# Kernel optimization log

Measured on AMD Instinct MI355X. Metric: run time of the kernel, lower is better.

## Reference

```python
"""Two-layer interleaved hybrid decoder trunk (causal).

Layer i uses token mixer (i mod 2): mixer 0 = grouped S5 diagonal complex state-space layer
(ZOH discretisation, associative scan over positions, Re(C.state) + D*u, GELU + full GLU);
mixer 1 = sliding-window (128) grouped-query attention with rotary positions and learned
per-head attention sinks, computed in banded 128-query blocks. Every mixer and every SwiGLU
channel mixer is wrapped in sandwich RMSNorm (pre-norm on the input, post-norm on the output,
post-norm output added to the residual).

Inputs: x (BATCH, SEQ, D_MODEL) float32, positions (BATCH, SEQ) int32, plus weights.
Output: (BATCH, SEQ, D_MODEL).
"""
import math
import jax, jax.numpy as jnp
from jax import lax

D_MODEL = 4096
BATCH = 4
SEQ = 4096
DEPTH = 2

N_MIXERS = 2
N_S5_LAYERS = (DEPTH + 1) // 2
N_ATTN_LAYERS = DEPTH // 2

S5_GROUP = 16
S5_GROUPS = D_MODEL // S5_GROUP
S5_STATE = 64
DT_MIN = 1e-3
DT_MAX = 1e-1

HEAD_DIM = 64
N_Q_HEADS = D_MODEL // HEAD_DIM
N_KV_HEADS = 8
Q_PER_KV = N_Q_HEADS // N_KV_HEADS
WINDOW = 128
BLOCK = 128
ROPE_THETA = 10000.0
Q_WIDTH = N_Q_HEADS * HEAD_DIM
KV_WIDTH = N_KV_HEADS * HEAD_DIM

D_FF = -(-8 * D_MODEL // (3 * 256)) * 256

EPS = 1e-6


def rms_norm(x, g):
    xf = x.astype(jnp.float32)
    y = xf * lax.rsqrt(jnp.mean(xf * xf, axis=-1, keepdims=True) + EPS)
    return (y * g.astype(jnp.float32)).astype(x.dtype)


def s5_mixer(h, lam_re, lam_im, log_step, b_re, b_im, c_re, c_im, d_skip,
             w_out1, b_out1, w_out2, b_out2):
    f32 = jnp.float32
    bsz, seq, _ = h.shape
    hf = h.astype(f32)
    u = hf.reshape(bsz, seq, S5_GROUPS, S5_GROUP).astype(jnp.complex64)
    lam = lax.complex(lam_re.astype(f32), lam_im.astype(f32))
    step = jnp.exp(log_step.astype(f32))[:, None]
    lam_bar = jnp.exp(lam * step)
    b = lax.complex(b_re.astype(f32), b_im.astype(f32))
    b_bar = ((lam_bar - 1.0) / lam)[..., None] * b
    bu = jnp.einsum('gpc,blgc->blgp', b_bar, u)
    a = jnp.broadcast_to(lam_bar, bu.shape)

    def combine(left, right):
        a_l, b_l = left
        a_r, b_r = right
        return a_r * a_l, a_r * b_l + b_r

    _, states = lax.associative_scan(combine, (a, bu), axis=1)
    c = lax.complex(c_re.astype(f32), c_im.astype(f32))
    y = jnp.einsum('gcp,blgp->blgc', c, states).real.reshape(bsz, seq, D_MODEL)
    y = y + d_skip.astype(f32) * hf
    g = jax.nn.gelu(y).astype(h.dtype)
    return (g @ w_out1 + b_out1) * jax.nn.sigmoid(g @ w_out2 + b_out2)


def rope(x, positions):
    half = HEAD_DIM // 2
    inv_freq = jnp.power(ROPE_THETA, -jnp.arange(half, dtype=jnp.float32) / half)
    ang = positions.astype(jnp.float32)[..., None] * inv_freq
    cos = jnp.cos(ang)[:, :, None, :]
    sin = jnp.sin(ang)[:, :, None, :]
    xf = x.astype(jnp.float32)
    x1, x2 = xf[..., :half], xf[..., half:]
    return jnp.concatenate([x1 * cos - x2 * sin, x2 * cos + x1 * sin], axis=-1).astype(x.dtype)


def swa_mixer(h, positions, w_qkv, b_qkv, w_o, b_o, sinks):
    bsz, seq, _ = h.shape
    nblk = seq // BLOCK
    qkv = h @ w_qkv + b_qkv
    q, k, v = jnp.split(qkv, [Q_WIDTH, Q_WIDTH + KV_WIDTH], axis=-1)
    q = rope(q.reshape(bsz, seq, N_Q_HEADS, HEAD_DIM), positions)
    k = rope(k.reshape(bsz, seq, N_KV_HEADS, HEAD_DIM), positions)
    v = v.reshape(bsz, seq, N_KV_HEADS, HEAD_DIM)
    qb = q.reshape(bsz, nblk, BLOCK, N_KV_HEADS, Q_PER_KV, HEAD_DIM)

    def band(t):
        tb = t.reshape(bsz, nblk, BLOCK, N_KV_HEADS, HEAD_DIM)
        prev = jnp.pad(tb[:, :-1], ((0, 0), (1, 0), (0, 0), (0, 0), (0, 0)))
        return jnp.concatenate([prev, tb], axis=2)

    kb, vb = band(k), band(v)
    scores = jnp.einsum('bnqkgd,bnskd->bnkgqs', qb, kb).astype(jnp.float32) * (HEAD_DIM ** -0.5)
    qi = jnp.arange(BLOCK)[:, None]
    si = jnp.arange(2 * BLOCK)[None, :]
    diff = BLOCK + qi - si
    band_ok = (diff >= 0) & (diff < WINDOW)
    blk = jnp.arange(nblk)[:, None, None]
    in_seq = (blk * BLOCK - BLOCK + si[None]) >= 0
    mask = band_ok[None] & in_seq
    scores = jnp.where(mask[None, :, None, None], scores, -jnp.inf)
    sink = jnp.broadcast_to(
        sinks.astype(jnp.float32).reshape(1, 1, N_KV_HEADS, Q_PER_KV, 1, 1),
        scores.shape[:-1] + (1,))
    probs = jax.nn.softmax(jnp.concatenate([scores, sink], axis=-1), axis=-1)[..., :-1]
    out = jnp.einsum('bnkgqs,bnskd->bnqkgd', probs.astype(v.dtype), vb)
    out = out.reshape(bsz, seq, Q_WIDTH)
    return out @ w_o + b_o


def swiglu(h, w_gate, w_up, w_down):
    return (jax.nn.silu(h @ w_gate) * (h @ w_up)) @ w_down


def setup_inputs(seed: int = 0) -> dict:
    key = jax.random.key(seed)
    ks = jax.random.split(key, 32)
    f32 = jnp.float32

    def nrm(k, shape, scale):
        return jax.random.normal(k, shape, f32) * scale

    x = jax.random.normal(ks[0], (BATCH, SEQ, D_MODEL), f32)
    offsets = jax.random.randint(ks[1], (BATCH, 1), 0, 1024, dtype=jnp.int32)
    positions = (offsets + jnp.arange(SEQ, dtype=jnp.int32)[None, :]).astype(jnp.int32)

    norm_pre_mix = 1.0 + nrm(ks[2], (DEPTH, D_MODEL), 0.02)
    norm_post_mix = 1.0 + nrm(ks[3], (DEPTH, D_MODEL), 0.02)
    norm_pre_ffn = 1.0 + nrm(ks[4], (DEPTH, D_MODEL), 0.02)
    norm_post_ffn = 1.0 + nrm(ks[5], (DEPTH, D_MODEL), 0.02)

    ns = N_S5_LAYERS
    n_idx = jnp.arange(S5_STATE, dtype=f32)
    s5_lam_re = -0.5 + nrm(ks[6], (ns, S5_GROUPS, S5_STATE), 0.01)
    s5_lam_im = math.pi * n_idx + nrm(ks[7], (ns, S5_GROUPS, S5_STATE), 0.01)
    s5_log_step = jax.random.uniform(ks[8], (ns, S5_GROUPS), f32,
                                     math.log(DT_MIN), math.log(DT_MAX))
    s5_b_re = nrm(ks[9], (ns, S5_GROUPS, S5_STATE, S5_GROUP), (2 * S5_GROUP) ** -0.5)
    s5_b_im = nrm(ks[10], (ns, S5_GROUPS, S5_STATE, S5_GROUP), (2 * S5_GROUP) ** -0.5)
    s5_c_re = nrm(ks[11], (ns, S5_GROUPS, S5_GROUP, S5_STATE), (2 * S5_STATE) ** -0.5)
    s5_c_im = nrm(ks[12], (ns, S5_GROUPS, S5_GROUP, S5_STATE), (2 * S5_STATE) ** -0.5)
    s5_d = nrm(ks[13], (ns, D_MODEL), 1.0)
    s5_w_out1 = nrm(ks[14], (ns, D_MODEL, D_MODEL), D_MODEL ** -0.5)
    s5_b_out1 = nrm(ks[15], (ns, D_MODEL), 0.01)
    s5_w_out2 = nrm(ks[16], (ns, D_MODEL, D_MODEL), D_MODEL ** -0.5)
    s5_b_out2 = nrm(ks[17], (ns, D_MODEL), 0.01)

    na = N_ATTN_LAYERS
    attn_w_qkv = nrm(ks[18], (na, D_MODEL, Q_WIDTH + 2 * KV_WIDTH), D_MODEL ** -0.5)
    attn_b_qkv = nrm(ks[19], (na, Q_WIDTH + 2 * KV_WIDTH), 0.01)
    attn_w_o = nrm(ks[20], (na, Q_WIDTH, D_MODEL), Q_WIDTH ** -0.5)
    attn_b_o = nrm(ks[21], (na, D_MODEL), 0.01)
    attn_sinks = nrm(ks[22], (na, N_Q_HEADS), 0.5)

    ffn_w_gate = nrm(ks[23], (DEPTH, D_MODEL, D_FF), D_MODEL ** -0.5)
    ffn_w_up = nrm(ks[24], (DEPTH, D_MODEL, D_FF), D_MODEL ** -0.5)
    ffn_w_down = nrm(ks[25], (DEPTH, D_FF, D_MODEL), D_FF ** -0.5)

    return {
        "x": x, "positions": positions,
        "norm_pre_mix": norm_pre_mix, "norm_post_mix": norm_post_mix,
        "norm_pre_ffn": norm_pre_ffn, "norm_post_ffn": norm_post_ffn,
        "s5_lam_re": s5_lam_re, "s5_lam_im": s5_lam_im, "s5_log_step": s5_log_step,
        "s5_b_re": s5_b_re, "s5_b_im": s5_b_im, "s5_c_re": s5_c_re, "s5_c_im": s5_c_im,
        "s5_d": s5_d, "s5_w_out1": s5_w_out1, "s5_b_out1": s5_b_out1,
        "s5_w_out2": s5_w_out2, "s5_b_out2": s5_b_out2,
        "attn_w_qkv": attn_w_qkv, "attn_b_qkv": attn_b_qkv,
        "attn_w_o": attn_w_o, "attn_b_o": attn_b_o, "attn_sinks": attn_sinks,
        "ffn_w_gate": ffn_w_gate, "ffn_w_up": ffn_w_up, "ffn_w_down": ffn_w_down,
    }


def reference(x, positions, norm_pre_mix, norm_post_mix, norm_pre_ffn, norm_post_ffn,
              s5_lam_re, s5_lam_im, s5_log_step, s5_b_re, s5_b_im, s5_c_re, s5_c_im,
              s5_d, s5_w_out1, s5_b_out1, s5_w_out2, s5_b_out2,
              attn_w_qkv, attn_b_qkv, attn_w_o, attn_b_o, attn_sinks,
              ffn_w_gate, ffn_w_up, ffn_w_down):
    h = x
    for i in range(DEPTH):
        j = i // N_MIXERS
        hn = rms_norm(h, norm_pre_mix[i])
        if i % N_MIXERS == 0:
            m = s5_mixer(hn, s5_lam_re[j], s5_lam_im[j], s5_log_step[j],
                         s5_b_re[j], s5_b_im[j], s5_c_re[j], s5_c_im[j], s5_d[j],
                         s5_w_out1[j], s5_b_out1[j], s5_w_out2[j], s5_b_out2[j])
        else:
            m = swa_mixer(hn, positions, attn_w_qkv[j], attn_b_qkv[j],
                          attn_w_o[j], attn_b_o[j], attn_sinks[j])
        h = h + rms_norm(m, norm_post_mix[i])
        f = swiglu(rms_norm(h, norm_pre_ffn[i]), ffn_w_gate[i], ffn_w_up[i], ffn_w_down[i])
        h = h + rms_norm(f, norm_post_ffn[i])
    return h
```

## Files before the change

### kernel.hip

```cpp
#include <hip/hip_runtime.h>
#include <cstdio>
#include <cstdint>

namespace pg8 {
#define PG8_LAS __attribute__((address_space(3)))
typedef unsigned short bf16_t;
typedef short bf16x8 __attribute__((ext_vector_type(8)));
typedef float f32x4 __attribute__((ext_vector_type(4)));
typedef unsigned u32x4 __attribute__((ext_vector_type(4)));
constexpr int BM = 256, BK = 64, HALF = 128, HTB = HALF * BK * 2, STAGE_BYTES = 8 * HTB, NXCD = 8, WGM = 8;

__host__ __device__ __forceinline__ int lds_byte(int r, int c) { const int st = (r >> 4) * 2 + (c >> 5), rr = r & 15, cc = c & 31, ob = rr * 64 + cc * 2; return st * 1024 + (ob ^ (((ob >> 9) & 1) << 5)); }
__host__ __device__ __forceinline__ void stage_rc(int b, int& R, int& C) { const int st = b / 1024, sb = b % 1024, swz = sb ^ (((sb >> 9) & 1) << 5); R = (st >> 1) * 16 + swz / 64; C = (st & 1) * 32 + (swz % 64) / 2; }
__host__ __device__ __forceinline__ int perm32(int rho) { const int n = rho >> 4, i = rho & 15; return 8 * (i >> 2) + 4 * n + (i & 3); }

struct Unit { int pm, pn; };
struct Gemm { const bf16_t* A; const bf16_t* Bt; int M, N, K; };

struct StaticOrder {
    int nM, nN, nwg, G, c;
    __host__ __device__ void init(int M, int N, int G_, int c_) { nM = M / BM; nN = N / BM; nwg = nM * nN; G = G_; c = c_; }
    __host__ __device__ bool next(int i, Unit& u) const {
        const long L = (long)i * G + c; if (L >= nwg) return false;
        int wgid = (int)L; { const int q = nwg / NXCD, r = nwg % NXCD, xcd = wgid % NXCD, off = wgid / NXCD; wgid = (xcd < r ? xcd * (q + 1) : r * (q + 1) + (xcd - r) * q) + off; }
        const int nig = WGM * nN, gid = wgid / nig, fm = gid * WGM, gsz = (nM - fm) < WGM ? (nM - fm) : WGM;
        u.pm = fm + ((wgid % nig) % gsz); u.pn = (wgid % nig) / gsz; return true;
    }
    __device__ __forceinline__ void a_ready(const Unit&) const {}
    __device__ __forceinline__ void done(const Unit&) const {}
};

__device__ __forceinline__ unsigned cvt_pk_bf16(float lo, float hi) { unsigned r; asm volatile("v_cvt_pk_bf16_f32 %0, %1, %2" : "=v"(r) : "v"(lo), "v"(hi)); return r; }


struct EpiPlain {
    static constexpr bool PERM = true, AFTER_DRAIN = false;
    bf16_t* O; int ldc; const float* bias;
    __device__ __forceinline__ void operator()(const f32x4 (&acc)[2][2][4][2], const Unit& u, int wr, int wc, int fr, int fq) const {
        const int row0 = u.pm * BM + wr * 64 + fr; const int col0 = u.pn * BM + wc * 32 + 8 * fq;
        f32x4 bv[2][2];
#pragma unroll
        for (int bj = 0; bj < 2; ++bj)
#pragma unroll
            for (int n = 0; n < 2; ++n) bv[bj][n] = bias ? *(const f32x4*)(bias + col0 + bj * HALF + 4 * n) : (f32x4){0.f, 0.f, 0.f, 0.f};
#pragma unroll
        for (int ai = 0; ai < 2; ++ai)
#pragma unroll
            for (int m = 0; m < 4; ++m) { bf16_t* rowp = O + (size_t)(row0 + ai * HALF + m * 16) * ldc + col0;
#pragma unroll
                for (int bj = 0; bj < 2; ++bj) { const f32x4 v0 = acc[ai][bj][m][0] + bv[bj][0], v1 = acc[ai][bj][m][1] + bv[bj][1];
                    u32x4 w; w.x = cvt_pk_bf16(v0[0], v0[1]); w.y = cvt_pk_bf16(v0[2], v0[3]); w.z = cvt_pk_bf16(v1[0], v1[1]); w.w = cvt_pk_bf16(v1[2], v1[3]);
                    *(u32x4*)(rowp + bj * HALF) = w; } }
    }
};
__device__ __forceinline__ float sigmoid_f(float x) { return __builtin_amdgcn_rcpf(1.0f + __builtin_amdgcn_exp2f(-1.4426950408889634f * x)); }
struct EpiGlu {
    static constexpr bool PERM = true, AFTER_DRAIN = false;
    bf16_t* O; int ldc; const float* b1; const float* b2;
    __device__ __forceinline__ void operator()(const f32x4 (&acc)[2][2][4][2], const Unit& u, int wr, int wc, int fr, int fq) const {
        const int row0 = u.pm * BM + wr * 64 + fr; const int col0 = u.pn * HALF + wc * 32 + 8 * fq;
        f32x4 bv[2][2];
#pragma unroll
        for (int n = 0; n < 2; ++n) { bv[0][n] = *(const f32x4*)(b1 + col0 + 4 * n); bv[1][n] = *(const f32x4*)(b2 + col0 + 4 * n); }
#pragma unroll
        for (int ai = 0; ai < 2; ++ai)
#pragma unroll
            for (int m = 0; m < 4; ++m) { bf16_t* rowp = O + (size_t)(row0 + ai * HALF + m * 16) * ldc + col0;
                f32x4 o[2];
#pragma unroll
                for (int n = 0; n < 2; ++n) { const f32x4 a = acc[ai][0][m][n] + bv[0][n], g = acc[ai][1][m][n] + bv[1][n];
#pragma unroll
                    for (int j = 0; j < 4; ++j) o[n][j] = a[j] * sigmoid_f(g[j]); }
                u32x4 w; w.x = cvt_pk_bf16(o[0][0], o[0][1]); w.y = cvt_pk_bf16(o[0][2], o[0][3]); w.z = cvt_pk_bf16(o[1][0], o[1][1]); w.w = cvt_pk_bf16(o[1][2], o[1][3]);
                *(u32x4*)rowp = w; }
    }
};
struct EpiSwiglu {
    static constexpr bool PERM = true, AFTER_DRAIN = false;
    bf16_t* O; int ldc; const float* rstd;
    __device__ __forceinline__ void operator()(const f32x4 (&acc)[2][2][4][2], const Unit& u, int wr, int wc, int fr, int fq) const {
        const int row0 = u.pm * BM + wr * 64 + fr; const int col0 = u.pn * HALF + wc * 32 + 8 * fq;
#pragma unroll
        for (int ai = 0; ai < 2; ++ai)
#pragma unroll
            for (int m = 0; m < 4; ++m) { const int row = row0 + ai * HALF + m * 16; const float rs = rstd[row]; bf16_t* rowp = O + (size_t)row * ldc + col0;
                f32x4 o[2];
#pragma unroll
                for (int n = 0; n < 2; ++n) { const f32x4 g = acc[ai][0][m][n] * rs, up = acc[ai][1][m][n] * rs;
#pragma unroll
                    for (int j = 0; j < 4; ++j) o[n][j] = g[j] * sigmoid_f(g[j]) * up[j]; }
                u32x4 w; w.x = cvt_pk_bf16(o[0][0], o[0][1]); w.y = cvt_pk_bf16(o[0][2], o[0][3]); w.z = cvt_pk_bf16(o[1][0], o[1][1]); w.w = cvt_pk_bf16(o[1][2], o[1][3]);
                *(u32x4*)rowp = w; }
    }
};
struct EpiQkv {
    static constexpr bool PERM = true, AFTER_DRAIN = false;
    bf16_t* Q; bf16_t* Kb; bf16_t* Vb; const float* rstd; const float* bias; const int* pos;
    __device__ __forceinline__ void operator()(const f32x4 (&acc)[2][2][4][2], const Unit& u, int wr, int wc, int fr, int fq) const {
        const int row0 = u.pm * BM + wr * 64 + fr; const int head = 4 * u.pn + wc;
        bf16_t* base; int ld, hcol;
        if (head < 64) { base = Q; ld = 4096; hcol = head * 64; } else if (head < 72) { base = Kb; ld = 512; hcol = (head - 64) * 64; } else { base = Vb; ld = 512; hcol = (head - 72) * 64; }
        const bool rope = head < 72;
        f32x4 bv[2][2];
#pragma unroll
        for (int bj = 0; bj < 2; ++bj)
#pragma unroll
            for (int n = 0; n < 2; ++n) bv[bj][n] = *(const f32x4*)(bias + head * 64 + 32 * bj + 8 * fq + 4 * n);
        float invf[2][4];
#pragma unroll
        for (int n = 0; n < 2; ++n)
#pragma unroll
            for (int j = 0; j < 4; ++j) invf[n][j] = exp2f(-(float)(8 * fq + 4 * n + j) * (13.287712379549449f / 32.0f));
#pragma unroll
        for (int ai = 0; ai < 2; ++ai)
#pragma unroll
            for (int m = 0; m < 4; ++m) { const int row = row0 + ai * HALF + m * 16; const float rs = rstd[row]; const float p = (float)pos[row];
                f32x4 v[2][2];
#pragma unroll
                for (int bj = 0; bj < 2; ++bj)
#pragma unroll
                    for (int n = 0; n < 2; ++n) v[bj][n] = acc[ai][bj][m][n] * rs + bv[bj][n];
                if (rope) {
#pragma unroll
                    for (int n = 0; n < 2; ++n)
#pragma unroll
                        for (int j = 0; j < 4; ++j) { const float ang = p * invf[n][j]; const float t = __builtin_amdgcn_fractf(ang * 0.15915494309189535f);
                            const float sn = __builtin_amdgcn_sinf(t), cs = __builtin_amdgcn_cosf(t); const float x1 = v[0][n][j], x2 = v[1][n][j];
                            v[0][n][j] = x1 * cs - x2 * sn; v[1][n][j] = x2 * cs + x1 * sn; }
                }
                bf16_t* rowp = base + (size_t)row * ld + hcol + 8 * fq;
#pragma unroll
                for (int bj = 0; bj < 2; ++bj) { u32x4 w; w.x = cvt_pk_bf16(v[bj][0][0], v[bj][0][1]); w.y = cvt_pk_bf16(v[bj][0][2], v[bj][0][3]); w.z = cvt_pk_bf16(v[bj][1][0], v[bj][1][1]); w.w = cvt_pk_bf16(v[bj][1][2], v[bj][1][3]);
                    *(u32x4*)(rowp + 32 * bj) = w; } }
    }
};

template <class Epi, class Sched, bool ALIGN_EPI = false, bool SP2 = false>
__device__ __forceinline__ void gemm_phase(PG8_LAS unsigned char* lds, const Gemm g, const Sched& S, const Epi& E) {
    const int tid = threadIdx.x, wid = __builtin_amdgcn_readfirstlane(tid >> 6), lane = tid & 63, wr = wid >> 2, wc = wid & 3, fr = lane & 15, fq = lane >> 4;
    const int K = g.K, nt = K / BK;
    unsigned voffA[2], voffB[2];
#pragma unroll
    for (int i = 0; i < 2; ++i) { int R, C; stage_rc(tid * 16 + i * 8192, R, C); const int Rb = Epi::PERM ? ((R & ~31) + perm32(R & 31)) : R;
        voffA[i] = (unsigned)(R * K + C) * 2u; voffB[i] = (unsigned)(Rb * K + C) * 2u; }
    const size_t kstep = (size_t)(BK * 2);
    const size_t hstep = (size_t)HALF * K * 2;
    const size_t tstep = 2 * hstep;
    const unsigned ldsw = (unsigned)wid * 1024u;
    const int aoff = lds_byte(wr * 64 + fr, fq * 8), boff = lds_byte(wc * 32 + fr, fq * 8);
#define PG8_SA(b, h) (((b) * 2 + (h)) * HTB)
#define PG8_SB(b, h) ((4 + (b) * 2 + (h)) * HTB)
#define PG8_STAGE(bufoff, gbase, voff) do { _Pragma("unroll") for (int _i = 0; _i < 2; ++_i) \
        __builtin_amdgcn_global_load_lds((const unsigned*)((const char*)(gbase) + (voff)[_i]), (PG8_LAS unsigned*)(lds + (bufoff) + ldsw + _i * 8192), 16, 0, 0); } while (0)
#define PG8_LDA(dst, b, h) do { _Pragma("unroll") for (int m = 0; m < 4; ++m) _Pragma("unroll") for (int k = 0; k < 2; ++k) dst[m][k] = *(const PG8_LAS bf16x8*)(lds + PG8_SA(b, h) + aoff + m * 2048 + k * 1024); } while (0)
#define PG8_LDB(dst, b, h) do { _Pragma("unroll") for (int n = 0; n < 2; ++n) _Pragma("unroll") for (int k = 0; k < 2; ++k) dst[n][k] = *(const PG8_LAS bf16x8*)(lds + PG8_SB(b, h) + boff + n * 2048 + k * 1024); } while (0)
#define PG8_MMA(ai, bj, At, Bt) do { __builtin_amdgcn_s_setprio(1); _Pragma("unroll") for (int m = 0; m < 4; ++m) _Pragma("unroll") for (int n = 0; n < 2; ++n) _Pragma("unroll") for (int k = 0; k < 2; ++k) \
        acc[ai][bj][m][n] = __builtin_amdgcn_mfma_f32_16x16x32_bf16(Bt[n][k], At[m][k], acc[ai][bj][m][n], 0, 0, 0); __builtin_amdgcn_s_setprio(0); } while (0)
#define PG8_WAIT_V(n) asm volatile("s_waitcnt vmcnt(" #n ")" ::: "memory")
#define PG8_WAIT_L(n) asm volatile("s_waitcnt lgkmcnt(" #n ")" ::: "memory")
#define PG8_BAR __builtin_amdgcn_s_barrier()
#define PG8_SCHED __builtin_amdgcn_sched_barrier(0)
    Unit cur, nxt; int ui = 0;
    if (!S.next(0, cur)) return;
    f32x4 acc[2][2][4][2];
#pragma unroll
    for (int a = 0; a < 2; ++a)
#pragma unroll
        for (int b = 0; b < 2; ++b)
#pragma unroll
            for (int m = 0; m < 4; ++m)
#pragma unroll
                for (int n = 0; n < 2; ++n) acc[a][b][m][n] = (f32x4){0.f, 0.f, 0.f, 0.f};
    bf16x8 At[4][2], B0[2][2], B1[2][2];
    const char* cA = (const char*)g.A + (size_t)cur.pm * tstep; const char* cB = (const char*)g.Bt + (size_t)cur.pn * tstep;
    S.a_ready(cur);
    if constexpr (SP2) {
        PG8_STAGE(PG8_SB(0, 0), cB, voffB); PG8_STAGE(PG8_SB(0, 1), cB + hstep, voffB); PG8_STAGE(PG8_SA(0, 0), cA, voffA); PG8_STAGE(PG8_SA(0, 1), cA + hstep, voffA);
        if (wr == 1) PG8_BAR;
        PG8_WAIT_V(2); PG8_BAR;
        PG8_STAGE(PG8_SB(1, 0), cB + kstep, voffB); PG8_STAGE(PG8_SA(1, 0), cA + kstep, voffA); PG8_STAGE(PG8_SB(1, 1), cB + hstep + kstep, voffB);
        PG8_WAIT_V(6); PG8_BAR;
    } else {
        PG8_STAGE(PG8_SB(0, 0), cB, voffB); PG8_STAGE(PG8_SA(0, 0), cA, voffA); PG8_STAGE(PG8_SB(0, 1), cB + hstep, voffB); PG8_STAGE(PG8_SA(0, 1), cA + hstep, voffA);
        if (wr == 1) PG8_BAR;
        PG8_WAIT_V(4); PG8_BAR;
        PG8_STAGE(PG8_SB(1, 0), cB + kstep, voffB); PG8_STAGE(PG8_SA(1, 0), cA + kstep, voffA); PG8_STAGE(PG8_SB(1, 1), cB + hstep + kstep, voffB);
        PG8_WAIT_V(6); PG8_BAR;
    }
    for (;;) {
        const bool has_next = S.next(ui + 1, nxt);
        const char* nA = has_next ? (const char*)g.A + (size_t)nxt.pm * tstep : cA; const char* nB = has_next ? (const char*)g.Bt + (size_t)nxt.pn * tstep : cB;
        for (int t = 0; t < nt; t += 2) {
            const bool last = (t == nt - 2);
            const char* a1 = cA + (size_t)(t + 1) * kstep;
            const char* a2 = last ? nA : cA + (size_t)(t + 2) * kstep; const char* b2 = last ? nB : cB + (size_t)(t + 2) * kstep;
            const char* a3 = a2 + kstep; const char* b3 = b2 + kstep;
            if (last && has_next) S.a_ready(nxt);
            if constexpr (SP2) {
            PG8_LDB(B0, 0, 0); PG8_LDB(B1, 0, 1); PG8_SCHED; PG8_LDA(At, 0, 0); PG8_STAGE(PG8_SA(1, 1), a1 + hstep, voffA);
            PG8_WAIT_V(8); PG8_WAIT_L(0); PG8_BAR; PG8_MMA(0, 0, At, B0); PG8_MMA(0, 1, At, B1); PG8_BAR; PG8_SCHED;
            PG8_LDA(At, 0, 1); PG8_STAGE(PG8_SB(0, 0), b2, voffB); PG8_STAGE(PG8_SB(0, 1), b2 + hstep, voffB); PG8_STAGE(PG8_SA(0, 0), a2, voffA);
            PG8_WAIT_V(8); PG8_WAIT_L(0); PG8_BAR; PG8_MMA(1, 0, At, B0); PG8_MMA(1, 1, At, B1); PG8_BAR; PG8_SCHED;
            PG8_LDB(B0, 1, 0); PG8_LDB(B1, 1, 1); PG8_SCHED; PG8_LDA(At, 1, 0); PG8_STAGE(PG8_SA(0, 1), a2 + hstep, voffA);
            PG8_WAIT_V(8); PG8_WAIT_L(0); PG8_BAR; PG8_MMA(0, 0, At, B0); PG8_MMA(0, 1, At, B1); PG8_BAR; PG8_SCHED;
            PG8_LDA(At, 1, 1); PG8_STAGE(PG8_SB(1, 0), b3, voffB); PG8_STAGE(PG8_SB(1, 1), b3 + hstep, voffB); PG8_STAGE(PG8_SA(1, 0), a3, voffA);
            PG8_WAIT_V(8); PG8_WAIT_L(0); PG8_BAR; PG8_MMA(1, 0, At, B0); PG8_MMA(1, 1, At, B1); PG8_BAR; PG8_SCHED;
            } else {
            PG8_LDB(B0, 0, 0); PG8_SCHED; PG8_LDA(At, 0, 0); PG8_STAGE(PG8_SA(1, 1), a1 + hstep, voffA);
            PG8_WAIT_L(8); PG8_BAR; PG8_WAIT_L(0); PG8_MMA(0, 0, At, B0); PG8_BAR; PG8_SCHED;
            PG8_LDB(B1, 0, 1); PG8_STAGE(PG8_SB(0, 0), b2, voffB);
            PG8_BAR; PG8_WAIT_L(0); PG8_MMA(0, 1, At, B1); PG8_BAR;
            PG8_LDA(At, 0, 1); PG8_STAGE(PG8_SA(0, 0), a2, voffA);
            PG8_BAR; PG8_WAIT_L(0); PG8_MMA(1, 0, At, B0); PG8_BAR; PG8_SCHED;
            PG8_STAGE(PG8_SB(0, 1), b2 + hstep, voffB);
            PG8_WAIT_V(6); PG8_BAR; PG8_MMA(1, 1, At, B1); PG8_BAR;
            PG8_LDB(B0, 1, 0); PG8_SCHED; PG8_LDA(At, 1, 0); PG8_STAGE(PG8_SA(0, 1), a2 + hstep, voffA);
            PG8_WAIT_L(8); PG8_BAR; PG8_WAIT_L(0); PG8_MMA(0, 0, At, B0); PG8_BAR; PG8_SCHED;
            PG8_LDB(B1, 1, 1); PG8_STAGE(PG8_SB(1, 0), b3, voffB);
            PG8_BAR; PG8_WAIT_L(0); PG8_MMA(0, 1, At, B1); PG8_BAR;
            PG8_LDA(At, 1, 1); PG8_STAGE(PG8_SA(1, 0), a3, voffA);
            PG8_BAR; PG8_WAIT_L(0); PG8_MMA(1, 0, At, B0); PG8_BAR; PG8_SCHED;
            PG8_STAGE(PG8_SB(1, 1), b3 + hstep, voffB);
            PG8_WAIT_V(6); PG8_BAR; PG8_MMA(1, 1, At, B1); PG8_BAR;
            }
        }
        if constexpr (ALIGN_EPI) { if (wr == 0) PG8_BAR; }
        if constexpr (!Epi::AFTER_DRAIN) { E(acc, cur, wr, wc, fr, fq); S.done(cur); }
        if (!has_next) break;
#pragma unroll
        for (int a = 0; a < 2; ++a)
#pragma unroll
            for (int b = 0; b < 2; ++b)
#pragma unroll
                for (int m = 0; m < 4; ++m)
#pragma unroll
                    for (int n = 0; n < 2; ++n) acc[a][b][m][n] = (f32x4){0.f, 0.f, 0.f, 0.f};
        cur = nxt; cA = nA; cB = nB; ++ui;
        if constexpr (ALIGN_EPI) { if (wr == 1) PG8_BAR; }
    }
    PG8_WAIT_V(0);
    if constexpr (!ALIGN_EPI) { if (wr == 0) PG8_BAR; }
    PG8_BAR;
#undef PG8_SA
#undef PG8_SB
#undef PG8_STAGE
#undef PG8_LDA
#undef PG8_LDB
#undef PG8_MMA
#undef PG8_WAIT_V
#undef PG8_WAIT_L
#undef PG8_BAR
#undef PG8_SCHED
}
}

constexpr int NWAVES = 8;
constexpr int D = 4096, NB = 4, SEQ = 4096, M = NB * SEQ, FF = 11008;
constexpr int NGLU = 2 * D, NUP = 2 * FF, NQKV = 5120;
constexpr int S5G = 256, S5P = 64, S5C = 16;
constexpr float EPS = 1e-6f;

constexpr size_t MiB = 1u << 20;
constexpr size_t WS_CTL = 0, CTL_ZERO_BYTES = 1 * MiB;
constexpr size_t WS_RS = 1 * MiB;
constexpr size_t WS_WGLU = 2 * MiB, WS_WUP0 = 66 * MiB, WS_WDN0 = 238 * MiB, WS_WQKV = 324 * MiB, WS_WO = 364 * MiB, WS_WUP1 = 396 * MiB, WS_WDN1 = 568 * MiB;
constexpr size_t WS_HB = 654 * MiB, WS_GA = 782 * MiB, WS_MB = 910 * MiB, WS_ACT = 1038 * MiB, WS_END = 1382 * MiB;
constexpr size_t WS_Q = WS_ACT, WS_K = WS_ACT + 128 * MiB, WS_V = WS_ACT + 144 * MiB;
constexpr int CW_BAR = 4096;

constexpr int RING_OFF = 0, RING_BYTES = 131072;
constexpr int LDSCTL_OFF = RING_BYTES, MISC_OFF = LDSCTL_OFF + 320;
constexpr int LDS_BYTES = 147456;

#define GAS __attribute__((address_space(1)))
#define LAS __attribute__((address_space(3)))
typedef unsigned short bf16;
typedef unsigned v4u __attribute__((ext_vector_type(4)));
typedef unsigned v2u __attribute__((ext_vector_type(2)));
typedef float f32x4 __attribute__((ext_vector_type(4)));
typedef float f32x16 __attribute__((ext_vector_type(16)));
typedef short bf16x8 __attribute__((ext_vector_type(8)));
using bf16x2 = __attribute__((ext_vector_type(2))) __bf16;
typedef GAS unsigned gu32;
#define LDS_WAIT() asm volatile("s_waitcnt lgkmcnt(0)" ::: "memory")
#define VM_WAIT() asm volatile("s_waitcnt vmcnt(0)" ::: "memory")
__device__ __forceinline__ unsigned pk2(float lo, float hi) { return pg8::cvt_pk_bf16(lo, hi); }
__device__ __forceinline__ float bf_lo(unsigned w) { return __uint_as_float(w << 16); }
__device__ __forceinline__ float bf_hi(unsigned w) { return __uint_as_float(w & 0xffff0000u); }

#define XB_TMO      128
#define XB_XCNT(j)  (256  + 64 * (j))
#define XB_XSUB(j)  (1280 + 64 * (j))
#define XB_XGEN(j)  (2304 + 64 * (j))
#define XB_TOP      3328
#define XB_TOPGEN   3392
#define XCD_BAR_WORDS 3456
#define XB_SPIN_CAP (1u << 18)

__device__ __forceinline__ unsigned xb_ld(unsigned* p)              { return __hip_atomic_load(p, __ATOMIC_RELAXED, __HIP_MEMORY_SCOPE_AGENT); }
__device__ __forceinline__ unsigned xb_add(unsigned* p, unsigned v) { return __hip_atomic_fetch_add(p, v, __ATOMIC_RELAXED, __HIP_MEMORY_SCOPE_AGENT); }
__device__ __forceinline__ unsigned xb_xcc_id() { return (unsigned)__builtin_amdgcn_s_getreg((3 << 11) | 20) & 0xFu; }
#define XB_SPIN(cond, bar) do { unsigned _sp = 0; while (cond) { __builtin_amdgcn_s_sleep(1); \
    if ((++_sp & 255u) == 0u) { if (xb_ld(&(bar)[XB_TMO])) break; if (_sp > XB_SPIN_CAP) { atomicAdd(&(bar)[XB_TMO], 1u); break; } } } } while (0)

struct XcdBarrier {
    unsigned* bar; unsigned x;
    volatile LAS unsigned* st;
};
__device__ __forceinline__ XcdBarrier xcd_barrier_post(unsigned* bar, volatile LAS unsigned* st) {
    XcdBarrier b; b.bar = bar; b.x = xb_xcc_id(); b.st = st;
    if (threadIdx.x == 0) (void)xb_add(&bar[XB_XCNT(b.x)], 1u);
    return b;
}
__device__ __forceinline__ void xcd_barrier_complete(unsigned* bar, unsigned x, unsigned& nloc, unsigned& nx) {
    const unsigned G = gridDim.x * gridDim.y * gridDim.z;
    unsigned sum, cnt, mine, sp = 0u;
    for (;;) {
        sum = 0u; cnt = 0u; mine = 0u;
#pragma unroll
        for (unsigned j = 0; j < 16; ++j) { const unsigned c = xb_ld(&bar[XB_XCNT(j)]); sum += c; cnt += (c > 0u) ? 1u : 0u; mine = (j == x) ? c : mine; }
        if (sum == G) break;
        __builtin_amdgcn_s_sleep(1);
        if ((++sp & 255u) == 0u) { if (xb_ld(&bar[XB_TMO])) break; if (sp > XB_SPIN_CAP) { atomicAdd(&bar[XB_TMO], 1u); break; } }
    }
    nloc = mine > 0u ? mine : 1u; nx = cnt > 0u ? cnt : 1u;
}
__device__ __forceinline__ void xcd_barrier(const XcdBarrier& b) {
    asm volatile("s_waitcnt vmcnt(0)" ::: "memory");
    __syncthreads();
    if (threadIdx.x == 0) {
        unsigned* bar = b.bar;
        __builtin_amdgcn_s_waitcnt(0);
        unsigned nloc = b.st[0], nx = b.st[1];
        if (nloc == 0u) { xcd_barrier_complete(bar, b.x, nloc, nx); b.st[0] = nloc; b.st[1] = nx; }
        const unsigned old = xb_add(&bar[XB_XSUB(b.x)], 1u);
        const unsigned gen = old / nloc;
        if (old + 1u == (gen + 1u) * nloc) {
            __builtin_amdgcn_fence(__ATOMIC_RELEASE, "agent");
            asm volatile("s_waitcnt vmcnt(0)" ::: "memory");
            const unsigned og = xb_add(&bar[XB_TOP], 1u);
            const unsigned tg = og / nx;
            if (og + 1u == (tg + 1u) * nx) xb_add(&bar[XB_TOPGEN], 1u);
            else XB_SPIN(xb_ld(&bar[XB_TOPGEN]) == tg, bar);
            __builtin_amdgcn_fence(__ATOMIC_ACQUIRE, "agent");
            xb_add(&bar[XB_XGEN(b.x)], 1u);
            asm volatile("s_waitcnt vmcnt(0)" ::: "memory");
        } else {
            XB_SPIN(xb_ld(&bar[XB_XGEN(b.x)]) == gen, bar);
            __builtin_amdgcn_fence(__ATOMIC_ACQUIRE, "agent");
            asm volatile("s_waitcnt vmcnt(0)" ::: "memory");
        }
    }
    __syncthreads();
}

struct Frame {
    LAS unsigned char* lds;
    int tid, lane, wave;
    int vcu, G;
};
__device__ __forceinline__ float wave_sum(float v) {
#pragma unroll
    for (int o = 1; o < 64; o <<= 1) v += __shfl_xor(v, o);
    return v;
}

__device__ __forceinline__ void p0_item(const float* __restrict__ W, int K, int N, bf16* __restrict__ WT, int drow0, const float* __restrict__ gain, LAS float* scr, int k0, int n0, int lane) {
#pragma unroll 8
    for (int i = 0; i < 32; ++i) { const int kk = 2 * i + (lane >> 5); scr[kk * 33 + (lane & 31)] = W[(size_t)(k0 + kk) * N + n0 + (lane & 31)]; }
    LDS_WAIT(); asm volatile("" ::: "memory");
    const int c = lane & 7;
    float gk[8];
#pragma unroll
    for (int e = 0; e < 8; ++e) gk[e] = gain ? gain[k0 + 8 * c + e] : 1.0f;
#pragma unroll
    for (int j = 0; j < 4; ++j) { const int n = (lane >> 3) + 8 * j; const LAS float* s = scr + (8 * c) * 33 + n;
        v4u o; o.x = pk2(s[0 * 33] * gk[0], s[1 * 33] * gk[1]); o.y = pk2(s[2 * 33] * gk[2], s[3 * 33] * gk[3]); o.z = pk2(s[4 * 33] * gk[4], s[5 * 33] * gk[5]); o.w = pk2(s[6 * 33] * gk[6], s[7 * 33] * gk[7]);
        *(GAS v4u*)(WT + (size_t)(drow0 + n) * K + k0 + 8 * c) = o; }
    LDS_WAIT(); asm volatile("" ::: "memory");
}
__device__ __forceinline__ int map_pair(int n0, int bj) { return 256 * (n0 >> 7) + 128 * bj + (n0 & 127); }
__device__ __forceinline__ int map_qkv(int n0) { const int head = n0 >> 6, bj = (n0 >> 5) & 1; return 256 * (head >> 2) + 128 * bj + 32 * (head & 3); }

struct Args { const void* in[26]; float* out; unsigned char* ws; };

__device__ __forceinline__ void p0_prologue(Frame& F, const Args& A) {
    LAS float* scr = (LAS float*)(F.lds + RING_OFF + F.wave * 16384);
    const int gw = F.vcu * NWAVES + F.wave, NGW = F.G * NWAVES;
    unsigned char* ws = A.ws;
    constexpr int I_SQ = (D / 64) * (D / 32);
    constexpr int I_UP = (D / 64) * (FF / 32);
    constexpr int I_DN = (FF / 64) * (D / 32);
    constexpr int I_QKV = (D / 64) * (NQKV / 32);
    constexpr int NITEMS = 2 * I_SQ + 2 * (2 * I_UP + I_DN) + I_QKV + I_SQ;
    const float* npm = (const float*)A.in[2];
    const float* npf = (const float*)A.in[4];
    for (int it = gw; it < NITEMS; it += NGW) {
        int r = it;
        if (r < 2 * I_SQ) { const int bj = r >= I_SQ; r -= bj * I_SQ; const int nblk = D / 32, kb = r / nblk, nb = r % nblk;
            p0_item((const float*)A.in[bj ? 16 : 14], D, D, (bf16*)(ws + WS_WGLU), map_pair(32 * nb, bj), nullptr, scr, 64 * kb, 32 * nb, F.lane); continue; }
        r -= 2 * I_SQ;
        bool done = false;
#pragma unroll
        for (int l = 0; l < 2; ++l) {
            if (done) break;
            if (r < 2 * I_UP) { const int bj = r >= I_UP; r -= bj * I_UP; const int nblk = FF / 32, kb = r / nblk, nb = r % nblk;
                p0_item((const float*)A.in[bj ? 24 : 23] + (size_t)l * D * FF, D, FF, (bf16*)(ws + (l ? WS_WUP1 : WS_WUP0)), map_pair(32 * nb, bj), npf + l * D, scr, 64 * kb, 32 * nb, F.lane); done = true; break; }
            r -= 2 * I_UP;
            if (r < I_DN) { const int nblk = D / 32, kb = r / nblk, nb = r % nblk;
                p0_item((const float*)A.in[25] + (size_t)l * FF * D, FF, D, (bf16*)(ws + (l ? WS_WDN1 : WS_WDN0)), 32 * nb, nullptr, scr, 64 * kb, 32 * nb, F.lane); done = true; break; }
            r -= I_DN;
        }
        if (done) continue;
        if (r < I_QKV) { const int nblk = NQKV / 32, kb = r / nblk, nb = r % nblk;
            p0_item((const float*)A.in[18], D, NQKV, (bf16*)(ws + WS_WQKV), map_qkv(32 * nb), npm + D, scr, 64 * kb, 32 * nb, F.lane); continue; }
        r -= I_QKV;
        { const int nblk = D / 32, kb = r / nblk, nb = r % nblk;
            p0_item((const float*)A.in[20], D, D, (bf16*)(ws + WS_WO), 32 * nb, nullptr, scr, 64 * kb, 32 * nb, F.lane); }
    }
    const float* x = (const float*)A.in[0]; float* rs0 = (float*)(ws + WS_RS);
    for (int m = gw; m < M; m += NGW) {
        const GAS f32x4* xr = (const GAS f32x4*)(x + (size_t)m * D) + F.lane; float s = 0.f;
#pragma unroll
        for (int j = 0; j < 16; ++j) { const f32x4 v = xr[64 * j]; s += (v.x * v.x + v.y * v.y) + (v.z * v.z + v.w * v.w); }
        s = wave_sum(s);
        if (F.lane == 0) rs0[m] = 1.0f / sqrtf(s * (1.0f / D) + EPS);
    }
}

__device__ __forceinline__ bf16x8 pack8(const f32x4 a, const f32x4 b) {
    v4u w; w.x = pk2(a.x, a.y); w.y = pk2(a.z, a.w); w.z = pk2(b.x, b.y); w.w = pk2(b.z, b.w); return __builtin_bit_cast(bf16x8, w);
}
__device__ __forceinline__ float gelu_tanh(float y) {
    const float z = 0.7978845608028654f * (y + 0.044715f * y * y * y);
    return y * __builtin_amdgcn_rcpf(1.0f + __builtin_amdgcn_exp2f(-2.0f * 1.4426950408889634f * z));
}
__device__ __forceinline__ void s5_phase(Frame& F, const Args& A) {
    const float* x = (const float*)A.in[0]; const float* rs0 = (const float*)(A.ws + WS_RS); const float* gain = (const float*)A.in[2];
    const float* lam_re = (const float*)A.in[6]; const float* lam_im = (const float*)A.in[7]; const float* log_step = (const float*)A.in[8];
    const float* b_re = (const float*)A.in[9]; const float* b_im = (const float*)A.in[10]; const float* c_re = (const float*)A.in[11]; const float* c_im = (const float*)A.in[12];
    const float* dsk = (const float*)A.in[13]; bf16* G = (bf16*)(A.ws + WS_GA);
    const int lane = F.lane;
    LAS unsigned char* wl = F.lds + RING_OFF + F.wave * 20480;
    LAS float* U = (LAS float*)wl;
    LAS unsigned char* Sim = wl + 10240;
    const int n = lane & 31, h = lane >> 5;
    const int cc = lane & 15, kq = lane >> 4;
    for (int item = F.vcu + F.G * F.wave; item < 2 * S5G; item += F.G * NWAVES) {
        const int g = item & (S5G - 1), bp = item >> 8;
        const float stp = expf(log_step[g]);
        float lr[2], li[2]; bf16x8 Bf[4];
#pragma unroll
        for (int q = 0; q < 2; ++q) { const int p = n + 32 * q;
            const float are = lam_re[g * S5P + p], aim = lam_im[g * S5P + p];
            const float e = expf(are * stp); float sn, cs; sincosf(aim * stp, &sn, &cs);
            lr[q] = e * cs; li[q] = e * sn;
            const float nr = lr[q] - 1.0f, ni = li[q], den = 1.0f / (are * are + aim * aim);
            const float cr = (nr * are + ni * aim) * den, ci = (ni * are - nr * aim) * den;
            const float* brp = b_re + ((size_t)(g * S5P + p) * S5C + 8 * h); const float* bip = b_im + ((size_t)(g * S5P + p) * S5C + 8 * h);
            const f32x4 br0 = *(const f32x4*)brp, br1 = *(const f32x4*)(brp + 4), bi0 = *(const f32x4*)bip, bi1 = *(const f32x4*)(bip + 4);
            Bf[2 * q] = pack8(cr * br0 - ci * bi0, cr * br1 - ci * bi1);
            Bf[2 * q + 1] = pack8(cr * bi0 + ci * br0, cr * bi1 + ci * br1); }
        bf16x8 Cf[4];
#pragma unroll
        for (int ks = 0; ks < 4; ++ks) { const size_t o = (size_t)(g * S5C + cc) * S5P + 16 * ks + 4 * kq;
            const f32x4 cr4 = *(const f32x4*)(c_re + o), ci4 = *(const f32x4*)(c_im + o);
            v4u w; w.x = pk2(cr4.x, -ci4.x); w.y = pk2(cr4.y, -ci4.y); w.z = pk2(cr4.z, -ci4.z); w.w = pk2(cr4.w, -ci4.w); Cf[ks] = __builtin_bit_cast(bf16x8, w); }
        const f32x4 d4 = *(const f32x4*)(dsk + g * S5C + 4 * kq);
        const f32x4 gq = *(const f32x4*)(gain + g * S5C + 4 * (lane & 3));
        float sr[2] = {0.f, 0.f}, si[2] = {0.f, 0.f};
        f32x4 xv[8]; float rv[8];
#define S5_ISSUE(L0) do { _Pragma("unroll") for (int i = 0; i < 8; ++i) { const int row = i * 16 + (lane >> 2); const int grow = (2 * bp + (row >> 6)) * SEQ + (L0) + (row & 63); \
            xv[i] = *(const f32x4*)(x + (size_t)grow * D + g * S5C + 4 * (lane & 3)); rv[i] = rs0[grow]; } } while (0)
        S5_ISSUE(0);
        for (int L0 = 0; L0 < SEQ; L0 += 64) {
#pragma unroll
            for (int i = 0; i < 8; ++i) { const int row = i * 16 + (lane >> 2); *(LAS f32x4*)(U + row * 20 + 4 * (lane & 3)) = xv[i] * rv[i] * gq; }
            if (L0 + 64 < SEQ) S5_ISSUE(L0 + 64);
#pragma unroll 1
            for (int st = 0; st < 4; ++st) {
                const LAS float* up = U + (((n >> 2) & 1) * 64 + 16 * st + (n & 3) + 4 * (n >> 3)) * 20 + 8 * h;
                const bf16x8 Af = pack8(*(const LAS f32x4*)up, *(const LAS f32x4*)(up + 4));
                f32x16 acc[4];
#pragma unroll
                for (int nb = 0; nb < 4; ++nb) { f32x16 z;
#pragma unroll
                    for (int r = 0; r < 16; ++r) z[r] = 0.f;
                    acc[nb] = __builtin_amdgcn_mfma_f32_32x32x16_bf16(Af, Bf[nb], z, 0, 0, 0); }
#pragma unroll
                for (int r = 0; r < 16; ++r)
#pragma unroll
                    for (int q = 0; q < 2; ++q) {
                        const float nr = fmaf(lr[q], sr[q], fmaf(-li[q], si[q], acc[2 * q][r]));
                        const float ni = fmaf(lr[q], si[q], fmaf(li[q], sr[q], acc[2 * q + 1][r]));
                        sr[q] = nr; si[q] = ni;
                        *(LAS unsigned*)(Sim + (16 * h + r) * 288 + 4 * (n + 32 * q)) = pk2(nr, ni);
                    }
#pragma unroll
                for (int hb = 0; hb < 2; ++hb) {
                    f32x4 y = {0.f, 0.f, 0.f, 0.f};
#pragma unroll
                    for (int ks = 0; ks < 4; ++ks) { const bf16x8 sb = *(const LAS bf16x8*)(Sim + (16 * hb + cc) * 288 + (32 * ks + 8 * kq) * 2);
                        y = __builtin_amdgcn_mfma_f32_16x16x32_bf16(Cf[ks], sb, y, 0, 0, 0); }
                    const f32x4 u4 = *(const LAS f32x4*)(U + (hb * 64 + 16 * st + cc) * 20 + 4 * kq);
                    const f32x4 v = y + d4 * u4;
                    v2u w; w.x = pk2(gelu_tanh(v.x), gelu_tanh(v.y)); w.y = pk2(gelu_tanh(v.z), gelu_tanh(v.w));
                    *(GAS v2u*)(G + (size_t)((2 * bp + hb) * SEQ + L0 + 16 * st + cc) * D + g * S5C + 4 * kq) = w;
                }
            }
        }
#undef S5_ISSUE
    }
}

template <bool LAST>
__device__ __forceinline__ void resid_phase(Frame& F, const bf16* __restrict__ mb, const float* hprev, float* hout, bf16* __restrict__ hb, float* __restrict__ rs_out, const float* __restrict__ gain) {
    const int gw = F.vcu * NWAVES + F.wave, NGW = F.G * NWAVES, lane = F.lane;
    f32x4 gv[8][2];
#pragma unroll
    for (int j = 0; j < 8; ++j) { gv[j][0] = *(const f32x4*)(gain + j * 512 + lane * 8); gv[j][1] = *(const f32x4*)(gain + j * 512 + lane * 8 + 4); }
    for (int m = gw; m < M; m += NGW) {
        v4u mv[8]; f32x4 hv[8][2];
#pragma unroll
        for (int j = 0; j < 8; ++j) { mv[j] = *(const GAS v4u*)(mb + (size_t)m * D + j * 512 + lane * 8);
            hv[j][0] = *(const GAS f32x4*)(hprev + (size_t)m * D + j * 512 + lane * 8); hv[j][1] = *(const GAS f32x4*)(hprev + (size_t)m * D + j * 512 + lane * 8 + 4); }
        float s = 0.f;
#pragma unroll
        for (int j = 0; j < 8; ++j) { const float a0 = bf_lo(mv[j].x), a1 = bf_hi(mv[j].x), a2 = bf_lo(mv[j].y), a3 = bf_hi(mv[j].y), a4 = bf_lo(mv[j].z), a5 = bf_hi(mv[j].z), a6 = bf_lo(mv[j].w), a7 = bf_hi(mv[j].w);
            s += (a0 * a0 + a1 * a1) + (a2 * a2 + a3 * a3) + (a4 * a4 + a5 * a5) + (a6 * a6 + a7 * a7); }
        s = wave_sum(s);
        const float rm = 1.0f / sqrtf(s * (1.0f / D) + EPS);
        float s2 = 0.f;
#pragma unroll
        for (int j = 0; j < 8; ++j) {
            const f32x4 m0 = {bf_lo(mv[j].x), bf_hi(mv[j].x), bf_lo(mv[j].y), bf_hi(mv[j].y)}, m1 = {bf_lo(mv[j].z), bf_hi(mv[j].z), bf_lo(mv[j].w), bf_hi(mv[j].w)};
            const f32x4 h0 = hv[j][0] + m0 * rm * gv[j][0], h1 = hv[j][1] + m1 * rm * gv[j][1];
            s2 += (h0.x * h0.x + h0.y * h0.y) + (h0.z * h0.z + h0.w * h0.w) + (h1.x * h1.x + h1.y * h1.y) + (h1.z * h1.z + h1.w * h1.w);
            *(GAS f32x4*)(hout + (size_t)m * D + j * 512 + lane * 8) = h0; *(GAS f32x4*)(hout + (size_t)m * D + j * 512 + lane * 8 + 4) = h1;
            if (!LAST) { v4u o; o.x = pk2(h0.x, h0.y); o.y = pk2(h0.z, h0.w); o.z = pk2(h1.x, h1.y); o.w = pk2(h1.z, h1.w);
                *(GAS v4u*)(hb + (size_t)m * D + j * 512 + lane * 8) = o; }
        }
        if (!LAST) { s2 = wave_sum(s2); if (lane == 0) rs_out[m] = 1.0f / sqrtf(s2 * (1.0f / D) + EPS); }
    }
}

constexpr int AK_ROW = 144, AV_ROW = 528;
constexpr int AK_OFF = 0, AV_OFF = 256 * AK_ROW;
__device__ __forceinline__ void attn_phase(Frame& F, const Args& A) {
    const bf16* Q = (const bf16*)(A.ws + WS_Q); const bf16* Kg = (const bf16*)(A.ws + WS_K); const bf16* Vg = (const bf16*)(A.ws + WS_V); bf16* O = (bf16*)(A.ws + WS_GA);
    const float* sinks = (const float*)A.in[22];
    LAS unsigned char* Ks = F.lds + RING_OFF + AK_OFF; LAS unsigned char* Vt = F.lds + RING_OFF + AV_OFF;
    const int tid = F.tid, lane = F.lane, col = lane & 31, h = lane >> 5;
    constexpr float SC = 0.125f * 1.4426950408889634f;
    for (int unit = F.vcu; unit < NB * 8 * 32; unit += F.G) {
        const int b = unit >> 8, kvh = (unit >> 5) & 7, qblk = unit & 31;
        const int key0 = 128 * (qblk - 1);
        __syncthreads();
#pragma unroll
        for (int i = 0; i < 4; ++i) { const int t = tid + 512 * i, kr = t >> 3, c = t & 7; const int ks = key0 + kr;
            v4u v = {0u, 0u, 0u, 0u}; if (ks >= 0) v = *(const GAS v4u*)(Kg + (size_t)(b * SEQ + ks) * 512 + kvh * 64 + 8 * c);
            *(LAS v4u*)(Ks + kr * AK_ROW + 16 * c) = v; }
#pragma unroll
        for (int i = 0; i < 2; ++i) { const int t = tid + 512 * i, kp = t & 127, c = t >> 7; const int ka = 2 * kp, ks = key0 + ka;
            v4u va = {0u, 0u, 0u, 0u}, vb = {0u, 0u, 0u, 0u};
            if (ks >= 0) { va = *(const GAS v4u*)(Vg + (size_t)(b * SEQ + ks) * 512 + kvh * 64 + 8 * c); vb = *(const GAS v4u*)(Vg + (size_t)(b * SEQ + ks + 1) * 512 + kvh * 64 + 8 * c); }
            const int kap = ka & 15, pos = (ka & ~15) + 8 * ((kap >> 2) & 1) + 4 * (kap >> 3) + (kap & 3);
            LAS unsigned char* dst = Vt + (8 * c) * AV_ROW + pos * 2;
            *(LAS unsigned*)(dst + 0 * AV_ROW) = (va.x & 0xffffu) | (vb.x << 16); *(LAS unsigned*)(dst + 1 * AV_ROW) = (va.x >> 16) | (vb.x & 0xffff0000u);
            *(LAS unsigned*)(dst + 2 * AV_ROW) = (va.y & 0xffffu) | (vb.y << 16); *(LAS unsigned*)(dst + 3 * AV_ROW) = (va.y >> 16) | (vb.y & 0xffff0000u);
            *(LAS unsigned*)(dst + 4 * AV_ROW) = (va.z & 0xffffu) | (vb.z << 16); *(LAS unsigned*)(dst + 5 * AV_ROW) = (va.z >> 16) | (vb.z & 0xffff0000u);
            *(LAS unsigned*)(dst + 6 * AV_ROW) = (va.w & 0xffffu) | (vb.w << 16); *(LAS unsigned*)(dst + 7 * AV_ROW) = (va.w >> 16) | (vb.w & 0xffff0000u); }
        __syncthreads();
        const int head = kvh * 8 + F.wave;
        const float sink2 = sinks[head] * 1.4426950408889634f;
#pragma unroll 1
        for (int qs = 0; qs < 4; ++qs) {
            const size_t qrow = (size_t)(b * SEQ + 128 * qblk + 32 * qs + col);
            bf16x8 qf[4];
#pragma unroll
            for (int s4 = 0; s4 < 4; ++s4) qf[s4] = *(const GAS bf16x8*)(Q + qrow * D + head * 64 + 16 * s4 + 8 * h);
            f32x16 sc[5];
#pragma unroll
            for (int t = 0; t < 5; ++t) {
#pragma unroll
                for (int r = 0; r < 16; ++r) sc[t][r] = 0.f;
#pragma unroll
                for (int s4 = 0; s4 < 4; ++s4) { const bf16x8 kf = *(const LAS bf16x8*)(Ks + (32 * (qs + t) + col) * AK_ROW + (16 * s4 + 8 * h) * 2);
                    sc[t] = __builtin_amdgcn_mfma_f32_32x32x16_bf16(kf, qf[s4], sc[t], 0, 0, 0); }
            }
            float mloc = -1e30f;
#pragma unroll
            for (int t = 0; t < 5; ++t) { const bool tile_ok = (qblk > 0) || (qs + t >= 4);
#pragma unroll
                for (int r = 0; r < 16; ++r) { const int row = (r & 3) + 8 * (r >> 2) + 4 * h;
                    bool ok = tile_ok; if (t == 0) ok = ok && (row > col); if (t == 4) ok = ok && (row <= col);
                    const float v = ok ? sc[t][r] * SC : -1e30f; sc[t][r] = v; mloc = fmaxf(mloc, v); } }
            float m2 = fmaxf(mloc, __shfl_xor(mloc, 32)); m2 = fmaxf(m2, sink2);
            float lloc = 0.f;
#pragma unroll
            for (int t = 0; t < 5; ++t)
#pragma unroll
                for (int r = 0; r < 16; ++r) { const float p = __builtin_amdgcn_exp2f(sc[t][r] - m2); sc[t][r] = p; lloc += p; }
            const float l = lloc + __shfl_xor(lloc, 32) + __builtin_amdgcn_exp2f(sink2 - m2);
            f32x16 o[2];
#pragma unroll
            for (int r = 0; r < 16; ++r) { o[0][r] = 0.f; o[1][r] = 0.f; }
#pragma unroll
            for (int t = 0; t < 5; ++t)
#pragma unroll
                for (int s2 = 0; s2 < 2; ++s2) {
                    v4u pw; pw.x = pk2(sc[t][8 * s2 + 0], sc[t][8 * s2 + 1]); pw.y = pk2(sc[t][8 * s2 + 2], sc[t][8 * s2 + 3]); pw.z = pk2(sc[t][8 * s2 + 4], sc[t][8 * s2 + 5]); pw.w = pk2(sc[t][8 * s2 + 6], sc[t][8 * s2 + 7]);
                    const bf16x8 pb = __builtin_bit_cast(bf16x8, pw);
#pragma unroll
                    for (int db = 0; db < 2; ++db) { const bf16x8 vf = *(const LAS bf16x8*)(Vt + (32 * db + col) * AV_ROW + (32 * (qs + t) + 16 * s2 + 8 * h) * 2);
                        o[db] = __builtin_amdgcn_mfma_f32_32x32x16_bf16(vf, pb, o[db], 0, 0, 0); }
                }
            const float inv = 1.0f / l;
#pragma unroll
            for (int db = 0; db < 2; ++db)
#pragma unroll
                for (int g4 = 0; g4 < 4; ++g4) { v2u w; w.x = pk2(o[db][4 * g4] * inv, o[db][4 * g4 + 1] * inv); w.y = pk2(o[db][4 * g4 + 2] * inv, o[db][4 * g4 + 3] * inv);
                    *(GAS v2u*)(O + qrow * D + head * 64 + 32 * db + 8 * g4 + 4 * h) = w; }
        }
    }
    __syncthreads();
}

__global__ void __launch_bounds__(NWAVES * 64, 2) fwd(Args args) {
    extern __shared__ __attribute__((aligned(16))) unsigned char lds[];
    Frame F;
    F.lds = (LAS unsigned char*)lds;
    F.tid = threadIdx.x; F.lane = F.tid & 63; F.wave = __builtin_amdgcn_readfirstlane(F.tid >> 6);
    F.G = gridDim.x; { const int bx = blockIdx.x; F.vcu = (F.G % 8 == 0) ? (bx % 8) * (F.G / 8) + bx / 8 : bx; }
    unsigned char* ws = args.ws;
    for (int u = F.tid; u < (LDS_BYTES - LDSCTL_OFF) / 4; u += NWAVES * 64) ((LAS unsigned*)(F.lds + LDSCTL_OFF))[u] = 0u;
    __syncthreads();
    XcdBarrier bar = xcd_barrier_post((unsigned*)(ws + WS_CTL) + CW_BAR, (volatile LAS unsigned*)(F.lds + MISC_OFF) + 8);
    float* rs = (float*)(ws + WS_RS);
    const float* x = (const float*)args.in[0];
    bf16* HB = (bf16*)(ws + WS_HB); bf16* GA = (bf16*)(ws + WS_GA); bf16* MB = (bf16*)(ws + WS_MB); bf16* ACT = (bf16*)(ws + WS_ACT);
    const float* n_post_mix = (const float*)args.in[3]; const float* n_post_ffn = (const float*)args.in[5];

    p0_prologue(F, args); xcd_barrier(bar);
    s5_phase(F, args); xcd_barrier(bar);
    { pg8::Gemm g{GA, (const bf16*)(ws + WS_WGLU), M, NGLU, D}; pg8::StaticOrder S; S.init(M, NGLU, F.G, (int)blockIdx.x);
      pg8::EpiGlu E{MB, D, (const float*)args.in[15], (const float*)args.in[17]};
      pg8::gemm_phase<pg8::EpiGlu, pg8::StaticOrder, true, true>(F.lds + RING_OFF, g, S, E); }
    xcd_barrier(bar);
    resid_phase<false>(F, MB, x, args.out, HB, rs + M, n_post_mix); xcd_barrier(bar);

#define FFN_PHASES(layer) do { \
        { pg8::Gemm g{HB, (const bf16*)(ws + (layer ? WS_WUP1 : WS_WUP0)), M, NUP, D}; pg8::StaticOrder S; S.init(M, NUP, F.G, (int)blockIdx.x); \
          pg8::EpiSwiglu E{ACT, FF, rs + (layer ? 3 : 1) * M}; \
          pg8::gemm_phase<pg8::EpiSwiglu, pg8::StaticOrder, true, true>(F.lds + RING_OFF, g, S, E); } \
        xcd_barrier(bar); \
        { pg8::Gemm g{ACT, (const bf16*)(ws + (layer ? WS_WDN1 : WS_WDN0)), M, D, FF}; pg8::StaticOrder S; S.init(M, D, F.G, (int)blockIdx.x); \
          pg8::EpiPlain E{MB, D, nullptr}; \
          pg8::gemm_phase<pg8::EpiPlain, pg8::StaticOrder, true, true>(F.lds + RING_OFF, g, S, E); } \
        xcd_barrier(bar); } while (0)
    FFN_PHASES(0);
    resid_phase<false>(F, MB, args.out, args.out, HB, rs + 2 * M, n_post_ffn); xcd_barrier(bar);
            { pg8::Gemm g{HB, (const bf16*)(ws + WS_WQKV), M, NQKV, D}; pg8::StaticOrder S; S.init(M, NQKV, F.G, (int)blockIdx.x);
              pg8::EpiQkv E{(bf16*)(ws + WS_Q), (bf16*)(ws + WS_K), (bf16*)(ws + WS_V), rs + 2 * M, (const float*)args.in[19], (const int*)args.in[1]};
              pg8::gemm_phase<pg8::EpiQkv, pg8::StaticOrder, true, true>(F.lds + RING_OFF, g, S, E); }
            xcd_barrier(bar);
            attn_phase(F, args); xcd_barrier(bar);
            { pg8::Gemm g{GA, (const bf16*)(ws + WS_WO), M, D, D}; pg8::StaticOrder S; S.init(M, D, F.G, (int)blockIdx.x);
              pg8::EpiPlain E{MB, D, (const float*)args.in[21]};
              pg8::gemm_phase<pg8::EpiPlain, pg8::StaticOrder, true, true>(F.lds + RING_OFF, g, S, E); }
            xcd_barrier(bar);
            resid_phase<false>(F, MB, args.out, args.out, HB, rs + 3 * M, n_post_mix + D); xcd_barrier(bar);
    FFN_PHASES(1);
    resid_phase<true>(F, MB, args.out, args.out, HB, rs, n_post_ffn + D);
}
extern "C" void kernel_launch(void* const* d_in, const int* in_sizes, int n_in, void* d_out, int out_size, void* d_ws, size_t ws_size, hipStream_t stream) {
    static int grid = 0;
    if (grid == 0) {
        if (n_in != 26 || in_sizes[0] != M * D || out_size != M * D || ws_size < WS_END) { fprintf(stderr, "kernel_launch: unexpected shapes (n_in %d, in0 %d, out %d, ws %zu); nothing launched\n", n_in, n_in > 0 ? in_sizes[0] : -1, out_size, ws_size); grid = -1; return; }
        int dev = 0, cus = 0, per_cu = 0;
        if (hipGetDevice(&dev) != hipSuccess || hipDeviceGetAttribute(&cus, hipDeviceAttributeMultiprocessorCount, dev) != hipSuccess) { grid = -1; return; }
        if (hipFuncSetAttribute((const void*)fwd, hipFuncAttributeMaxDynamicSharedMemorySize, LDS_BYTES) != hipSuccess) { fprintf(stderr, "kernel_launch: hipFuncSetAttribute failed\n"); grid = -1; return; }
        if (hipOccupancyMaxActiveBlocksPerMultiprocessor(&per_cu, (const void*)fwd, NWAVES * 64, LDS_BYTES) != hipSuccess || per_cu < 1)
            fprintf(stderr, "kernel_launch: note: occupancy query reports %d workgroups per CU\n", per_cu);
        (void)hipGetLastError();
        grid = cus;
    }
    if (grid < 0) return;
    if (hipMemsetAsync((char*)d_ws + WS_CTL, 0, CTL_ZERO_BYTES, stream) != hipSuccess) { fprintf(stderr, "kernel_launch: hipMemsetAsync failed\n"); return; }
    Args a{};
    for (int i = 0; i < 26; ++i) a.in[i] = d_in[i];
    a.out = (float*)d_out; a.ws = (unsigned char*)d_ws;
    hipLaunchKernelGGL(fwd, dim3(grid), dim3(NWAVES * 64), LDS_BYTES, stream, a);
    const hipError_t le = hipPeekAtLastError();
    if (le != hipSuccess) fprintf(stderr, "kernel_launch: launch failed: %s\n", hipGetErrorName(le));
}
```

Baseline: 9.667 ms.

## Segment the S5 scan across waves and keep the residual stream in bf16

```diff
diff --git a/kernel.hip b/kernel.hip
--- a/kernel.hip
+++ b/kernel.hip
@@ -137,7 +137,8 @@
 
 template <class Epi, class Sched, bool ALIGN_EPI = false, bool SP2 = false>
 __device__ __forceinline__ void gemm_phase(PG8_LAS unsigned char* lds, const Gemm g, const Sched& S, const Epi& E) {
-    const int tid = threadIdx.x, wid = __builtin_amdgcn_readfirstlane(tid >> 6), lane = tid & 63, wr = wid >> 2, wc = wid & 3, fr = lane & 15, fq = lane >> 4;
+    int tid = threadIdx.x; asm volatile("" : "+v"(tid));
+    const int wid = __builtin_amdgcn_readfirstlane(tid >> 6), lane = tid & 63, wr = wid >> 2, wc = wid & 3, fr = lane & 15, fq = lane >> 4;
     const int K = g.K, nt = K / BK;
     unsigned voffA[2], voffB[2];
 #pragma unroll
@@ -359,6 +360,7 @@
     int tid, lane, wave;
     int vcu, G;
 };
+__device__ __forceinline__ void refresh(Frame& F) { int t = threadIdx.x; asm volatile("" : "+v"(t)); F.tid = t; F.lane = t & 63; F.wave = __builtin_amdgcn_readfirstlane(t >> 6); }
 __device__ __forceinline__ float wave_sum(float v) {
 #pragma unroll
     for (int o = 1; o < 64; o <<= 1) v += __shfl_xor(v, o);
@@ -383,42 +385,46 @@
 __device__ __forceinline__ int map_qkv(int n0) { const int head = n0 >> 6, bj = (n0 >> 5) & 1; return 256 * (head >> 2) + 128 * bj + 32 * (head & 3); }
 
 struct Args { const void* in[26]; float* out; unsigned char* ws; };
-
-__device__ __forceinline__ void p0_prologue(Frame& F, const Args& A) {
+typedef const __attribute__((address_space(4))) Args* KArgs;
+__device__ __forceinline__ KArgs kargs() { KArgs p = (KArgs)__builtin_amdgcn_kernarg_segment_ptr(); asm volatile("" : "+s"(p)); return p; }
+
+__device__ __forceinline__ void p0_prologue(Frame& F) {
+    refresh(F);
+    const KArgs A_ = kargs();
     LAS float* scr = (LAS float*)(F.lds + RING_OFF + F.wave * 16384);
     const int gw = F.vcu * NWAVES + F.wave, NGW = F.G * NWAVES;
-    unsigned char* ws = A.ws;
+    unsigned char* ws = A_->ws;
     constexpr int I_SQ = (D / 64) * (D / 32);
     constexpr int I_UP = (D / 64) * (FF / 32);
     constexpr int I_DN = (FF / 64) * (D / 32);
     constexpr int I_QKV = (D / 64) * (NQKV / 32);
     constexpr int NITEMS = 2 * I_SQ + 2 * (2 * I_UP + I_DN) + I_QKV + I_SQ;
-    const float* npm = (const float*)A.in[2];
-    const float* npf = (const float*)A.in[4];
+    const float* npm = (const float*)A_->in[2];
+    const float* npf = (const float*)A_->in[4];
     for (int it = gw; it < NITEMS; it += NGW) {
         int r = it;
         if (r < 2 * I_SQ) { const int bj = r >= I_SQ; r -= bj * I_SQ; const int nblk = D / 32, kb = r / nblk, nb = r % nblk;
-            p0_item((const float*)A.in[bj ? 16 : 14], D, D, (bf16*)(ws + WS_WGLU), map_pair(32 * nb, bj), nullptr, scr, 64 * kb, 32 * nb, F.lane); continue; }
+            p0_item((const float*)A_->in[bj ? 16 : 14], D, D, (bf16*)(ws + WS_WGLU), map_pair(32 * nb, bj), nullptr, scr, 64 * kb, 32 * nb, F.lane); continue; }
         r -= 2 * I_SQ;
         bool done = false;
 #pragma unroll
         for (int l = 0; l < 2; ++l) {
             if (done) break;
             if (r < 2 * I_UP) { const int bj = r >= I_UP; r -= bj * I_UP; const int nblk = FF / 32, kb = r / nblk, nb = r % nblk;
-                p0_item((const float*)A.in[bj ? 24 : 23] + (size_t)l * D * FF, D, FF, (bf16*)(ws + (l ? WS_WUP1 : WS_WUP0)), map_pair(32 * nb, bj), npf + l * D, scr, 64 * kb, 32 * nb, F.lane); done = true; break; }
+                p0_item((const float*)A_->in[bj ? 24 : 23] + (size_t)l * D * FF, D, FF, (bf16*)(ws + (l ? WS_WUP1 : WS_WUP0)), map_pair(32 * nb, bj), npf + l * D, scr, 64 * kb, 32 * nb, F.lane); done = true; break; }
             r -= 2 * I_UP;
             if (r < I_DN) { const int nblk = D / 32, kb = r / nblk, nb = r % nblk;
-                p0_item((const float*)A.in[25] + (size_t)l * FF * D, FF, D, (bf16*)(ws + (l ? WS_WDN1 : WS_WDN0)), 32 * nb, nullptr, scr, 64 * kb, 32 * nb, F.lane); done = true; break; }
+                p0_item((const float*)A_->in[25] + (size_t)l * FF * D, FF, D, (bf16*)(ws + (l ? WS_WDN1 : WS_WDN0)), 32 * nb, nullptr, scr, 64 * kb, 32 * nb, F.lane); done = true; break; }
             r -= I_DN;
         }
         if (done) continue;
         if (r < I_QKV) { const int nblk = NQKV / 32, kb = r / nblk, nb = r % nblk;
-            p0_item((const float*)A.in[18], D, NQKV, (bf16*)(ws + WS_WQKV), map_qkv(32 * nb), npm + D, scr, 64 * kb, 32 * nb, F.lane); continue; }
+            p0_item((const float*)A_->in[18], D, NQKV, (bf16*)(ws + WS_WQKV), map_qkv(32 * nb), npm + D, scr, 64 * kb, 32 * nb, F.lane); continue; }
         r -= I_QKV;
         { const int nblk = D / 32, kb = r / nblk, nb = r % nblk;
-            p0_item((const float*)A.in[20], D, D, (bf16*)(ws + WS_WO), 32 * nb, nullptr, scr, 64 * kb, 32 * nb, F.lane); }
-    }
-    const float* x = (const float*)A.in[0]; float* rs0 = (float*)(ws + WS_RS);
+            p0_item((const float*)A_->in[20], D, D, (bf16*)(ws + WS_WO), 32 * nb, nullptr, scr, 64 * kb, 32 * nb, F.lane); }
+    }
+    const float* x = (const float*)A_->in[0]; float* rs0 = (float*)(ws + WS_RS);
     for (int m = gw; m < M; m += NGW) {
         const GAS f32x4* xr = (const GAS f32x4*)(x + (size_t)m * D) + F.lane; float s = 0.f;
 #pragma unroll
@@ -435,26 +441,79 @@
     const float z = 0.7978845608028654f * (y + 0.044715f * y * y * y);
     return y * __builtin_amdgcn_rcpf(1.0f + __builtin_amdgcn_exp2f(-2.0f * 1.4426950408889634f * z));
 }
-__device__ __forceinline__ void s5_phase(Frame& F, const Args& A) {
-    const float* x = (const float*)A.in[0]; const float* rs0 = (const float*)(A.ws + WS_RS); const float* gain = (const float*)A.in[2];
-    const float* lam_re = (const float*)A.in[6]; const float* lam_im = (const float*)A.in[7]; const float* log_step = (const float*)A.in[8];
-    const float* b_re = (const float*)A.in[9]; const float* b_im = (const float*)A.in[10]; const float* c_re = (const float*)A.in[11]; const float* c_im = (const float*)A.in[12];
-    const float* dsk = (const float*)A.in[13]; bf16* G = (bf16*)(A.ws + WS_GA);
-    const int lane = F.lane;
-    LAS unsigned char* wl = F.lds + RING_OFF + F.wave * 20480;
+template <bool FULL>
+__device__ __forceinline__ void s5_run(const float* __restrict__ x, const float* __restrict__ rs0, bf16* __restrict__ G, LAS float* U, LAS unsigned char* Sim, int g, int bp, int t0, int nt, int lane,
+                                       const bf16x8 (&Bf)[4], const bf16x8 (&Cf)[4], const float (&lr)[2], const float (&li)[2], f32x4 d4, f32x4 gq, float (&sr)[2], float (&si)[2]) {
+    const int n = lane & 31, h = lane >> 5, cc = lane & 15, kq = lane >> 4;
+    f32x4 xv[4]; float rv[4];
+#define S5_ISSUE(L0) do { _Pragma("unroll") for (int i = 0; i < 4; ++i) { const int row = i * 16 + (lane >> 2); const int grow = (2 * bp + (row >> 5)) * SEQ + (L0) + (row & 31); \
+        xv[i] = *(const f32x4*)(x + (size_t)grow * D + g * S5C + 4 * (lane & 3)); rv[i] = rs0[grow]; } } while (0)
+    S5_ISSUE(t0);
+    for (int L0 = t0; L0 < t0 + nt; L0 += 32) {
+#pragma unroll
+        for (int i = 0; i < 4; ++i) { const int row = i * 16 + (lane >> 2); *(LAS f32x4*)(U + row * 20 + 4 * (lane & 3)) = xv[i] * rv[i] * gq; }
+        if (L0 + 32 < t0 + nt) S5_ISSUE(L0 + 32);
+#pragma unroll 1
+        for (int st = 0; st < 2; ++st) {
+            const LAS float* up = U + (((n >> 2) & 1) * 32 + 16 * st + (n & 3) + 4 * (n >> 3)) * 20 + 8 * h;
+            const bf16x8 Af = pack8(*(const LAS f32x4*)up, *(const LAS f32x4*)(up + 4));
+            f32x16 acc[4];
+#pragma unroll
+            for (int nb = 0; nb < 4; ++nb) { f32x16 z;
+#pragma unroll
+                for (int r = 0; r < 16; ++r) z[r] = 0.f;
+                acc[nb] = __builtin_amdgcn_mfma_f32_32x32x16_bf16(Af, Bf[nb], z, 0, 0, 0); }
+#pragma unroll
+            for (int r = 0; r < 16; ++r)
+#pragma unroll
+                for (int q = 0; q < 2; ++q) {
+                    const float nr = fmaf(lr[q], sr[q], fmaf(-li[q], si[q], acc[2 * q][r]));
+                    const float ni = fmaf(lr[q], si[q], fmaf(li[q], sr[q], acc[2 * q + 1][r]));
+                    sr[q] = nr; si[q] = ni;
+                    if (FULL) *(LAS unsigned*)(Sim + (16 * h + r) * 288 + 4 * (n + 32 * q)) = pk2(nr, ni);
+                }
+            if (FULL) {
+#pragma unroll
+                for (int hb = 0; hb < 2; ++hb) {
+                    f32x4 y = {0.f, 0.f, 0.f, 0.f};
+#pragma unroll
+                    for (int ks = 0; ks < 4; ++ks) { const bf16x8 sb = *(const LAS bf16x8*)(Sim + (16 * hb + cc) * 288 + (32 * ks + 8 * kq) * 2);
+                        y = __builtin_amdgcn_mfma_f32_16x16x32_bf16(Cf[ks], sb, y, 0, 0, 0); }
+                    const f32x4 u4 = *(const LAS f32x4*)(U + (hb * 32 + 16 * st + cc) * 20 + 4 * kq);
+                    const f32x4 v = y + d4 * u4;
+                    v2u w; w.x = pk2(gelu_tanh(v.x), gelu_tanh(v.y)); w.y = pk2(gelu_tanh(v.z), gelu_tanh(v.w));
+                    *(GAS v2u*)(G + (size_t)((2 * bp + hb) * SEQ + L0 + 16 * st + cc) * D + g * S5C + 4 * kq) = w;
+                }
+            }
+        }
+    }
+#undef S5_ISSUE
+}
+__device__ __forceinline__ void s5_phase(Frame& F) {
+    refresh(F);
+    const KArgs A_ = kargs();
+    const float* x = (const float*)A_->in[0]; const float* rs0 = (const float*)(A_->ws + WS_RS); const float* gain = (const float*)A_->in[2];
+    const float* lam_re = (const float*)A_->in[6]; const float* lam_im = (const float*)A_->in[7]; const float* log_step = (const float*)A_->in[8];
+    const float* b_re = (const float*)A_->in[9]; const float* b_im = (const float*)A_->in[10]; const float* c_re = (const float*)A_->in[11]; const float* c_im = (const float*)A_->in[12];
+    const float* dsk = (const float*)A_->in[13]; bf16* G = (bf16*)(A_->ws + WS_GA);
+    const int lane = F.lane, w = F.wave, bp = w >> 2, seg = w & 3;
+    constexpr int SEGT = SEQ / 4;
+    LAS unsigned char* wl = F.lds + RING_OFF + w * 14336;
     LAS float* U = (LAS float*)wl;
-    LAS unsigned char* Sim = wl + 10240;
-    const int n = lane & 31, h = lane >> 5;
-    const int cc = lane & 15, kq = lane >> 4;
-    for (int item = F.vcu + F.G * F.wave; item < 2 * S5G; item += F.G * NWAVES) {
-        const int g = item & (S5G - 1), bp = item >> 8;
+    LAS unsigned char* Sim = wl + 5120;
+    LAS float* E = (LAS float*)(F.lds + RING_OFF + 8 * 14336);
+    const int n = lane & 31, h = lane >> 5, cc = lane & 15, kq = lane >> 4;
+    for (int g = F.vcu; g < S5G; g += F.G) {
         const float stp = expf(log_step[g]);
-        float lr[2], li[2]; bf16x8 Bf[4];
+        float lr[2], li[2], Lr[2], Li[2]; bf16x8 Bf[4];
 #pragma unroll
         for (int q = 0; q < 2; ++q) { const int p = n + 32 * q;
             const float are = lam_re[g * S5P + p], aim = lam_im[g * S5P + p];
-            const float e = expf(are * stp); float sn, cs; sincosf(aim * stp, &sn, &cs);
+            const float zr = are * stp, zi = aim * stp;
+            const float e = expf(zr); float sn, cs; sincosf(zi, &sn, &cs);
             lr[q] = e * cs; li[q] = e * sn;
+            const float e2 = expf(zr * (float)SEGT); float sn2, cs2; sincosf(zi * (float)SEGT, &sn2, &cs2);
+            Lr[q] = e2 * cs2; Li[q] = e2 * sn2;
             const float nr = lr[q] - 1.0f, ni = li[q], den = 1.0f / (are * are + aim * aim);
             const float cr = (nr * are + ni * aim) * den, ci = (ni * are - nr * aim) * den;
             const float* brp = b_re + ((size_t)(g * S5P + p) * S5C + 8 * h); const float* bip = b_im + ((size_t)(g * S5P + p) * S5C + 8 * h);
@@ -465,65 +524,38 @@
 #pragma unroll
         for (int ks = 0; ks < 4; ++ks) { const size_t o = (size_t)(g * S5C + cc) * S5P + 16 * ks + 4 * kq;
             const f32x4 cr4 = *(const f32x4*)(c_re + o), ci4 = *(const f32x4*)(c_im + o);
-            v4u w; w.x = pk2(cr4.x, -ci4.x); w.y = pk2(cr4.y, -ci4.y); w.z = pk2(cr4.z, -ci4.z); w.w = pk2(cr4.w, -ci4.w); Cf[ks] = __builtin_bit_cast(bf16x8, w); }
+            v4u wv; wv.x = pk2(cr4.x, -ci4.x); wv.y = pk2(cr4.y, -ci4.y); wv.z = pk2(cr4.z, -ci4.z); wv.w = pk2(cr4.w, -ci4.w); Cf[ks] = __builtin_bit_cast(bf16x8, wv); }
         const f32x4 d4 = *(const f32x4*)(dsk + g * S5C + 4 * kq);
         const f32x4 gq = *(const f32x4*)(gain + g * S5C + 4 * (lane & 3));
         float sr[2] = {0.f, 0.f}, si[2] = {0.f, 0.f};
-        f32x4 xv[8]; float rv[8];
-#define S5_ISSUE(L0) do { _Pragma("unroll") for (int i = 0; i < 8; ++i) { const int row = i * 16 + (lane >> 2); const int grow = (2 * bp + (row >> 6)) * SEQ + (L0) + (row & 63); \
-            xv[i] = *(const f32x4*)(x + (size_t)grow * D + g * S5C + 4 * (lane & 3)); rv[i] = rs0[grow]; } } while (0)
-        S5_ISSUE(0);
-        for (int L0 = 0; L0 < SEQ; L0 += 64) {
-#pragma unroll
-            for (int i = 0; i < 8; ++i) { const int row = i * 16 + (lane >> 2); *(LAS f32x4*)(U + row * 20 + 4 * (lane & 3)) = xv[i] * rv[i] * gq; }
-            if (L0 + 64 < SEQ) S5_ISSUE(L0 + 64);
-#pragma unroll 1
-            for (int st = 0; st < 4; ++st) {
-                const LAS float* up = U + (((n >> 2) & 1) * 64 + 16 * st + (n & 3) + 4 * (n >> 3)) * 20 + 8 * h;
-                const bf16x8 Af = pack8(*(const LAS f32x4*)up, *(const LAS f32x4*)(up + 4));
-                f32x16 acc[4];
-#pragma unroll
-                for (int nb = 0; nb < 4; ++nb) { f32x16 z;
-#pragma unroll
-                    for (int r = 0; r < 16; ++r) z[r] = 0.f;
-                    acc[nb] = __builtin_amdgcn_mfma_f32_32x32x16_bf16(Af, Bf[nb], z, 0, 0, 0); }
-#pragma unroll
-                for (int r = 0; r < 16; ++r)
-#pragma unroll
-                    for (int q = 0; q < 2; ++q) {
-                        const float nr = fmaf(lr[q], sr[q], fmaf(-li[q], si[q], acc[2 * q][r]));
-                        const float ni = fmaf(lr[q], si[q], fmaf(li[q], sr[q], acc[2 * q + 1][r]));
-                        sr[q] = nr; si[q] = ni;
-                        *(LAS unsigned*)(Sim + (16 * h + r) * 288 + 4 * (n + 32 * q)) = pk2(nr, ni);
-                    }
-#pragma unroll
-                for (int hb = 0; hb < 2; ++hb) {
-                    f32x4 y = {0.f, 0.f, 0.f, 0.f};
-#pragma unroll
-                    for (int ks = 0; ks < 4; ++ks) { const bf16x8 sb = *(const LAS bf16x8*)(Sim + (16 * hb + cc) * 288 + (32 * ks + 8 * kq) * 2);
-                        y = __builtin_amdgcn_mfma_f32_16x16x32_bf16(Cf[ks], sb, y, 0, 0, 0); }
-                    const f32x4 u4 = *(const LAS f32x4*)(U + (hb * 64 + 16 * st + cc) * 20 + 4 * kq);
-                    const f32x4 v = y + d4 * u4;
-                    v2u w; w.x = pk2(gelu_tanh(v.x), gelu_tanh(v.y)); w.y = pk2(gelu_tanh(v.z), gelu_tanh(v.w));
-                    *(GAS v2u*)(G + (size_t)((2 * bp + hb) * SEQ + L0 + 16 * st + cc) * D + g * S5C + 4 * kq) = w;
-                }
-            }
+        if (seg < 3) s5_run<false>(x, rs0, G, U, Sim, g, bp, seg * SEGT, SEGT, lane, Bf, Cf, lr, li, d4, gq, sr, si);
+#pragma unroll
+        for (int q = 0; q < 2; ++q) { E[((w * 2 + q) * 2 + 0) * 64 + lane] = sr[q]; E[((w * 2 + q) * 2 + 1) * 64 + lane] = si[q]; }
+        __syncthreads();
+        sr[0] = sr[1] = si[0] = si[1] = 0.f;
+        for (int j = 0; j < seg; ++j) {
+#pragma unroll
+            for (int q = 0; q < 2; ++q) { const float er = E[(((bp * 4 + j) * 2 + q) * 2 + 0) * 64 + lane], ei = E[(((bp * 4 + j) * 2 + q) * 2 + 1) * 64 + lane];
+                const float nr = Lr[q] * sr[q] - Li[q] * si[q] + er, ni = Lr[q] * si[q] + Li[q] * sr[q] + ei; sr[q] = nr; si[q] = ni; }
         }
-#undef S5_ISSUE
-    }
-}
-
-template <bool LAST>
-__device__ __forceinline__ void resid_phase(Frame& F, const bf16* __restrict__ mb, const float* hprev, float* hout, bf16* __restrict__ hb, float* __restrict__ rs_out, const float* __restrict__ gain) {
+        s5_run<true>(x, rs0, G, U, Sim, g, bp, seg * SEGT, SEGT, lane, Bf, Cf, lr, li, d4, gq, sr, si);
+        __syncthreads();
+    }
+}
+
+template <int MODE>
+__device__ __forceinline__ void resid_phase(Frame& F, const bf16* __restrict__ mb, const float* __restrict__ xin, bf16* hb, float* __restrict__ outp, float* __restrict__ rs_out, const float* __restrict__ gain) {
+    refresh(F);
     const int gw = F.vcu * NWAVES + F.wave, NGW = F.G * NWAVES, lane = F.lane;
-    f32x4 gv[8][2];
-#pragma unroll
-    for (int j = 0; j < 8; ++j) { gv[j][0] = *(const f32x4*)(gain + j * 512 + lane * 8); gv[j][1] = *(const f32x4*)(gain + j * 512 + lane * 8 + 4); }
+    LAS float* gl = (LAS float*)(F.lds + RING_OFF);
+    for (int i = F.tid; i < D / 4; i += NWAVES * 64) *(LAS f32x4*)(gl + 4 * i) = *(const f32x4*)(gain + 4 * i);
+    __syncthreads();
     for (int m = gw; m < M; m += NGW) {
-        v4u mv[8]; f32x4 hv[8][2];
-#pragma unroll
-        for (int j = 0; j < 8; ++j) { mv[j] = *(const GAS v4u*)(mb + (size_t)m * D + j * 512 + lane * 8);
-            hv[j][0] = *(const GAS f32x4*)(hprev + (size_t)m * D + j * 512 + lane * 8); hv[j][1] = *(const GAS f32x4*)(hprev + (size_t)m * D + j * 512 + lane * 8 + 4); }
+        v4u mv[8]; f32x4 hx[MODE == 0 ? 8 : 1][2]; v4u hq[MODE == 0 ? 1 : 8];
+#pragma unroll
+        for (int j = 0; j < 8; ++j) { const size_t o = (size_t)m * D + j * 512 + lane * 8; mv[j] = *(const GAS v4u*)(mb + o);
+            if (MODE == 0) { hx[j % (MODE == 0 ? 8 : 1)][0] = *(const GAS f32x4*)(xin + o); hx[j % (MODE == 0 ? 8 : 1)][1] = *(const GAS f32x4*)(xin + o + 4); }
+            else hq[j % (MODE == 0 ? 1 : 8)] = *(const GAS v4u*)(hb + o); }
         float s = 0.f;
 #pragma unroll
         for (int j = 0; j < 8; ++j) { const float a0 = bf_lo(mv[j].x), a1 = bf_hi(mv[j].x), a2 = bf_lo(mv[j].y), a3 = bf_hi(mv[j].y), a4 = bf_lo(mv[j].z), a5 = bf_hi(mv[j].z), a6 = bf_lo(mv[j].w), a7 = bf_hi(mv[j].w);
@@ -532,23 +564,29 @@
         const float rm = 1.0f / sqrtf(s * (1.0f / D) + EPS);
         float s2 = 0.f;
 #pragma unroll
-        for (int j = 0; j < 8; ++j) {
+        for (int j = 0; j < 8; ++j) { const size_t o = (size_t)m * D + j * 512 + lane * 8;
+            const f32x4 g0 = *(const LAS f32x4*)(gl + j * 512 + lane * 8), g1 = *(const LAS f32x4*)(gl + j * 512 + lane * 8 + 4);
             const f32x4 m0 = {bf_lo(mv[j].x), bf_hi(mv[j].x), bf_lo(mv[j].y), bf_hi(mv[j].y)}, m1 = {bf_lo(mv[j].z), bf_hi(mv[j].z), bf_lo(mv[j].w), bf_hi(mv[j].w)};
-            const f32x4 h0 = hv[j][0] + m0 * rm * gv[j][0], h1 = hv[j][1] + m1 * rm * gv[j][1];
-            s2 += (h0.x * h0.x + h0.y * h0.y) + (h0.z * h0.z + h0.w * h0.w) + (h1.x * h1.x + h1.y * h1.y) + (h1.z * h1.z + h1.w * h1.w);
-            *(GAS f32x4*)(hout + (size_t)m * D + j * 512 + lane * 8) = h0; *(GAS f32x4*)(hout + (size_t)m * D + j * 512 + lane * 8 + 4) = h1;
-            if (!LAST) { v4u o; o.x = pk2(h0.x, h0.y); o.y = pk2(h0.z, h0.w); o.z = pk2(h1.x, h1.y); o.w = pk2(h1.z, h1.w);
-                *(GAS v4u*)(hb + (size_t)m * D + j * 512 + lane * 8) = o; }
+            f32x4 p0, p1;
+            if (MODE == 0) { p0 = hx[j % (MODE == 0 ? 8 : 1)][0]; p1 = hx[j % (MODE == 0 ? 8 : 1)][1]; }
+            else { const v4u t = hq[j % (MODE == 0 ? 1 : 8)]; p0 = (f32x4){bf_lo(t.x), bf_hi(t.x), bf_lo(t.y), bf_hi(t.y)}; p1 = (f32x4){bf_lo(t.z), bf_hi(t.z), bf_lo(t.w), bf_hi(t.w)}; }
+            const f32x4 h0 = p0 + m0 * rm * g0, h1 = p1 + m1 * rm * g1;
+            if (MODE == 2) { *(GAS f32x4*)(outp + o) = h0; *(GAS f32x4*)(outp + o + 4) = h1; }
+            else { s2 += (h0.x * h0.x + h0.y * h0.y) + (h0.z * h0.z + h0.w * h0.w) + (h1.x * h1.x + h1.y * h1.y) + (h1.z * h1.z + h1.w * h1.w);
+                v4u w; w.x = pk2(h0.x, h0.y); w.y = pk2(h0.z, h0.w); w.z = pk2(h1.x, h1.y); w.w = pk2(h1.z, h1.w); *(GAS v4u*)(hb + o) = w; }
         }
-        if (!LAST) { s2 = wave_sum(s2); if (lane == 0) rs_out[m] = 1.0f / sqrtf(s2 * (1.0f / D) + EPS); }
-    }
+        if (MODE != 2) { s2 = wave_sum(s2); if (lane == 0) rs_out[m] = 1.0f / sqrtf(s2 * (1.0f / D) + EPS); }
+    }
+    __syncthreads();
 }
 
 constexpr int AK_ROW = 144, AV_ROW = 528;
 constexpr int AK_OFF = 0, AV_OFF = 256 * AK_ROW;
-__device__ __forceinline__ void attn_phase(Frame& F, const Args& A) {
-    const bf16* Q = (const bf16*)(A.ws + WS_Q); const bf16* Kg = (const bf16*)(A.ws + WS_K); const bf16* Vg = (const bf16*)(A.ws + WS_V); bf16* O = (bf16*)(A.ws + WS_GA);
-    const float* sinks = (const float*)A.in[22];
+__device__ __forceinline__ void attn_phase(Frame& F) {
+    refresh(F);
+    const KArgs A_ = kargs();
+    const bf16* Q = (const bf16*)(A_->ws + WS_Q); const bf16* Kg = (const bf16*)(A_->ws + WS_K); const bf16* Vg = (const bf16*)(A_->ws + WS_V); bf16* O = (bf16*)(A_->ws + WS_GA);
+    const float* sinks = (const float*)A_->in[22];
     LAS unsigned char* Ks = F.lds + RING_OFF + AK_OFF; LAS unsigned char* Vt = F.lds + RING_OFF + AV_OFF;
     const int tid = F.tid, lane = F.lane, col = lane & 31, h = lane >> 5;
     constexpr float SC = 0.125f * 1.4426950408889634f;
@@ -626,53 +664,37 @@
     __syncthreads();
 }
 
-__global__ void __launch_bounds__(NWAVES * 64, 2) fwd(Args args) {
+#define GEMM_PHASE(EPI, Aptr, Wptr, NN, KK, ...) do { pg8::Gemm g{(const bf16*)(Aptr), (const bf16*)(Wptr), M, NN, KK}; pg8::StaticOrder S; S.init(M, NN, F.G, (int)blockIdx.x); \
+        pg8::EPI E{__VA_ARGS__}; pg8::gemm_phase<pg8::EPI, pg8::StaticOrder, true, true>(F.lds + RING_OFF, g, S, E); } while (0)
+__global__ void __launch_bounds__(NWAVES * 64, 2) fwd(Args args_unused) {
     extern __shared__ __attribute__((aligned(16))) unsigned char lds[];
     Frame F;
     F.lds = (LAS unsigned char*)lds;
     F.tid = threadIdx.x; F.lane = F.tid & 63; F.wave = __builtin_amdgcn_readfirstlane(F.tid >> 6);
     F.G = gridDim.x; { const int bx = blockIdx.x; F.vcu = (F.G % 8 == 0) ? (bx % 8) * (F.G / 8) + bx / 8 : bx; }
-    unsigned char* ws = args.ws;
     for (int u = F.tid; u < (LDS_BYTES - LDSCTL_OFF) / 4; u += NWAVES * 64) ((LAS unsigned*)(F.lds + LDSCTL_OFF))[u] = 0u;
     __syncthreads();
-    XcdBarrier bar = xcd_barrier_post((unsigned*)(ws + WS_CTL) + CW_BAR, (volatile LAS unsigned*)(F.lds + MISC_OFF) + 8);
-    float* rs = (float*)(ws + WS_RS);
-    const float* x = (const float*)args.in[0];
-    bf16* HB = (bf16*)(ws + WS_HB); bf16* GA = (bf16*)(ws + WS_GA); bf16* MB = (bf16*)(ws + WS_MB); bf16* ACT = (bf16*)(ws + WS_ACT);
-    const float* n_post_mix = (const float*)args.in[3]; const float* n_post_ffn = (const float*)args.in[5];
-
-    p0_prologue(F, args); xcd_barrier(bar);
-    s5_phase(F, args); xcd_barrier(bar);
-    { pg8::Gemm g{GA, (const bf16*)(ws + WS_WGLU), M, NGLU, D}; pg8::StaticOrder S; S.init(M, NGLU, F.G, (int)blockIdx.x);
-      pg8::EpiGlu E{MB, D, (const float*)args.in[15], (const float*)args.in[17]};
-      pg8::gemm_phase<pg8::EpiGlu, pg8::StaticOrder, true, true>(F.lds + RING_OFF, g, S, E); }
-    xcd_barrier(bar);
-    resid_phase<false>(F, MB, x, args.out, HB, rs + M, n_post_mix); xcd_barrier(bar);
-
-#define FFN_PHASES(layer) do { \
-        { pg8::Gemm g{HB, (const bf16*)(ws + (layer ? WS_WUP1 : WS_WUP0)), M, NUP, D}; pg8::StaticOrder S; S.init(M, NUP, F.G, (int)blockIdx.x); \
-          pg8::EpiSwiglu E{ACT, FF, rs + (layer ? 3 : 1) * M}; \
-          pg8::gemm_phase<pg8::EpiSwiglu, pg8::StaticOrder, true, true>(F.lds + RING_OFF, g, S, E); } \
-        xcd_barrier(bar); \
-        { pg8::Gemm g{ACT, (const bf16*)(ws + (layer ? WS_WDN1 : WS_WDN0)), M, D, FF}; pg8::StaticOrder S; S.init(M, D, F.G, (int)blockIdx.x); \
-          pg8::EpiPlain E{MB, D, nullptr}; \
-          pg8::gemm_phase<pg8::EpiPlain, pg8::StaticOrder, true, true>(F.lds + RING_OFF, g, S, E); } \
-        xcd_barrier(bar); } while (0)
-    FFN_PHASES(0);
-    resid_phase<false>(F, MB, args.out, args.out, HB, rs + 2 * M, n_post_ffn); xcd_barrier(bar);
-            { pg8::Gemm g{HB, (const bf16*)(ws + WS_WQKV), M, NQKV, D}; pg8::StaticOrder S; S.init(M, NQKV, F.G, (int)blockIdx.x);
-              pg8::EpiQkv E{(bf16*)(ws + WS_Q), (bf16*)(ws + WS_K), (bf16*)(ws + WS_V), rs + 2 * M, (const float*)args.in[19], (const int*)args.in[1]};
-              pg8::gemm_phase<pg8::EpiQkv, pg8::StaticOrder, true, true>(F.lds + RING_OFF, g, S, E); }
-            xcd_barrier(bar);
-            attn_phase(F, args); xcd_barrier(bar);
-            { pg8::Gemm g{GA, (const bf16*)(ws + WS_WO), M, D, D}; pg8::StaticOrder S; S.init(M, D, F.G, (int)blockIdx.x);
-              pg8::EpiPlain E{MB, D, (const float*)args.in[21]};
-              pg8::gemm_phase<pg8::EpiPlain, pg8::StaticOrder, true, true>(F.lds + RING_OFF, g, S, E); }
-            xcd_barrier(bar);
-            resid_phase<false>(F, MB, args.out, args.out, HB, rs + 3 * M, n_post_mix + D); xcd_barrier(bar);
-    FFN_PHASES(1);
-    resid_phase<true>(F, MB, args.out, args.out, HB, rs, n_post_ffn + D);
-}
+    XcdBarrier bar = xcd_barrier_post((unsigned*)(kargs()->ws + WS_CTL) + CW_BAR, (volatile LAS unsigned*)(F.lds + MISC_OFF) + 8);
+#define WSP(off) (kargs()->ws + (off))
+#define RSP(i) ((float*)(kargs()->ws + WS_RS) + (size_t)(i) * M)
+#define INF(i) ((const float*)kargs()->in[i])
+
+    p0_prologue(F); xcd_barrier(bar);
+    s5_phase(F); xcd_barrier(bar);
+    GEMM_PHASE(EpiGlu, WSP(WS_GA), WSP(WS_WGLU), NGLU, D, (bf16*)WSP(WS_MB), D, INF(15), INF(17)); xcd_barrier(bar);
+    { const KArgs a = kargs(); resid_phase<0>(F, (const bf16*)(a->ws + WS_MB), (const float*)a->in[0], (bf16*)(a->ws + WS_HB), nullptr, (float*)(a->ws + WS_RS) + M, (const float*)a->in[3]); } xcd_barrier(bar);
+    GEMM_PHASE(EpiSwiglu, WSP(WS_HB), WSP(WS_WUP0), NUP, D, (bf16*)WSP(WS_ACT), FF, RSP(1)); xcd_barrier(bar);
+    GEMM_PHASE(EpiPlain, WSP(WS_ACT), WSP(WS_WDN0), D, FF, (bf16*)WSP(WS_MB), D, nullptr); xcd_barrier(bar);
+    { const KArgs a = kargs(); resid_phase<1>(F, (const bf16*)(a->ws + WS_MB), nullptr, (bf16*)(a->ws + WS_HB), nullptr, (float*)(a->ws + WS_RS) + 2 * M, (const float*)a->in[5]); } xcd_barrier(bar);
+    GEMM_PHASE(EpiQkv, WSP(WS_HB), WSP(WS_WQKV), NQKV, D, (bf16*)WSP(WS_Q), (bf16*)WSP(WS_K), (bf16*)WSP(WS_V), RSP(2), INF(19), (const int*)kargs()->in[1]); xcd_barrier(bar);
+    attn_phase(F); xcd_barrier(bar);
+    GEMM_PHASE(EpiPlain, WSP(WS_GA), WSP(WS_WO), D, D, (bf16*)WSP(WS_MB), D, INF(21)); xcd_barrier(bar);
+    { const KArgs a = kargs(); resid_phase<1>(F, (const bf16*)(a->ws + WS_MB), nullptr, (bf16*)(a->ws + WS_HB), nullptr, (float*)(a->ws + WS_RS) + 3 * M, (const float*)a->in[3] + D); } xcd_barrier(bar);
+    GEMM_PHASE(EpiSwiglu, WSP(WS_HB), WSP(WS_WUP1), NUP, D, (bf16*)WSP(WS_ACT), FF, RSP(3)); xcd_barrier(bar);
+    GEMM_PHASE(EpiPlain, WSP(WS_ACT), WSP(WS_WDN1), D, FF, (bf16*)WSP(WS_MB), D, nullptr); xcd_barrier(bar);
+    { const KArgs a = kargs(); resid_phase<2>(F, (const bf16*)(a->ws + WS_MB), nullptr, (bf16*)(a->ws + WS_HB), a->out, nullptr, (const float*)a->in[5] + D); }
+}
+
 extern "C" void kernel_launch(void* const* d_in, const int* in_sizes, int n_in, void* d_out, int out_size, void* d_ws, size_t ws_size, hipStream_t stream) {
     static int grid = 0;
     if (grid == 0) {
```

Measured after the change: 9.458 ms. 1.02x faster.
